# Performance work log

Hardware: AMD Instinct MI355X
Metric: run time of the kernel (lower is better)

The kernel has to match this reference:

```python
"""Hybrid bidirectional encoder trunk: DEPTH layers applied with the same weights to two request groups.

Inputs:
  x_prompt   (BATCH, SEQ, D_MODEL)          mem_prompt (BATCH, 256, D_MODEL)
  x_sample   (DEC_BATCH, DEC_SEQ, D_MODEL)  mem_sample (DEC_BATCH, 256, D_MODEL)
  + learned parameters (stacked over layers).
Outputs: (y_prompt (BATCH, SEQ, D_MODEL), y_sample (DEC_BATCH, DEC_SEQ, D_MODEL)).

Even layers: [MLA | GQA(qk-norm, 2-D axial rotary)] parallel head groups.
Odd layers:  [2-D neighbourhood attention | differential attention] parallel head groups.
Every layer: mixer -> cross-attention into memory tokens -> squared-ReLU MLP, all pre-RMSNorm.
"""
import math
import jax, jax.numpy as jnp
from jax import lax
import numpy as np

D_MODEL = 2048
BATCH = 8
SEQ = 4096
DEPTH = 4
DEC_BATCH = 4
DEC_SEQ = 4096

GRID_W = 64
Q_BLOCK = 128
HEAD_DIM = 128
ROPE_THETA = 10000.0
EPS = 1e-6
N_EVEN = (DEPTH + 1) // 2
N_ODD = DEPTH // 2
MLA_HEADS = 8
MLA_Q_LORA = 512
MLA_KV_LORA = 512
MLA_NOPE = 128
MLA_ROPE = 64
MLA_V = 128
GQA_HEADS = 8
GQA_KV_HEADS = 2
NA_HEADS = 8
NA_WIN_H = 8
NA_WIN_W = 16
DIFF_HEADS = 4
DIFF_V = 2 * HEAD_DIM
MEM_LEN = 256
MEM_HEADS = 4
D_FF = 4 * D_MODEL

AB_SPLITS = [MLA_Q_LORA, MLA_KV_LORA, MLA_ROPE, GQA_HEADS * HEAD_DIM,
             GQA_KV_HEADS * HEAD_DIM, GQA_KV_HEADS * HEAD_DIM]
CD_SPLITS = [NA_HEADS * HEAD_DIM] * 3 + [DIFF_HEADS * 2 * HEAD_DIM] * 2 + [DIFF_HEADS * DIFF_V]
AB_IN = sum(AB_SPLITS)
CD_IN = sum(CD_SPLITS)
MIX_AB = MLA_HEADS * MLA_V + GQA_HEADS * HEAD_DIM
MIX_CD = NA_HEADS * HEAD_DIM + DIFF_HEADS * DIFF_V


def rms_norm(x, g):
    xf = x.astype(jnp.float32)
    y = xf * lax.rsqrt(jnp.mean(xf * xf, axis=-1, keepdims=True) + EPS)
    return (y * g.astype(jnp.float32)).astype(x.dtype)


def rope_cos_sin(pos, dim):
    inv = ROPE_THETA ** (-jnp.arange(0, dim, 2, dtype=jnp.float32) / dim)
    ang = pos.astype(jnp.float32)[:, None] * inv[None, :]
    return jnp.cos(ang)[None, :, None, :], jnp.sin(ang)[None, :, None, :]


def apply_rope(x, cs):
    cos, sin = cs
    x1, x2 = jnp.split(x.astype(jnp.float32), 2, axis=-1)
    return jnp.concatenate([x1 * cos - x2 * sin, x2 * cos + x1 * sin], axis=-1).astype(x.dtype)


def axial_rope(x, cs_row, cs_col):
    half = x.shape[-1] // 2
    return jnp.concatenate([apply_rope(x[..., :half], cs_row), apply_rope(x[..., half:], cs_col)], axis=-1)


def sweep_query_blocks(fn, *qs):
    b, s = qs[0].shape[:2]
    nb = s // Q_BLOCK
    blocked = tuple(jnp.moveaxis(q.reshape(b, nb, Q_BLOCK, *q.shape[2:]), 1, 0) for q in qs)
    out = lax.map(lambda a: fn(a[0], *a[1:]), (jnp.arange(nb),) + blocked)
    return jnp.moveaxis(out, 0, 1).reshape(b, s, *out.shape[3:])


def dense_attention(q, k, v, scale):
    def block(i, qb):
        s = jnp.einsum('bqhgd,bkhd->bhgqk', qb, k).astype(jnp.float32) * scale
        p = jax.nn.softmax(s, axis=-1).astype(v.dtype)
        return jnp.einsum('bhgqk,bkhd->bqhgd', p, v)
    return sweep_query_blocks(block, q)


def mla_mixer(c_q, c_kv, k_rope, q_norm, w_q_b, kv_norm, w_kv_b, cs_rope):
    b, s, _ = c_q.shape
    q = (rms_norm(c_q, q_norm) @ w_q_b).reshape(b, s, MLA_HEADS, MLA_NOPE + MLA_ROPE)
    q = jnp.concatenate([q[..., :MLA_NOPE], apply_rope(q[..., MLA_NOPE:], cs_rope)], axis=-1)
    kv = (rms_norm(c_kv, kv_norm) @ w_kv_b).reshape(b, s, MLA_HEADS, MLA_NOPE + MLA_V)
    k_r = apply_rope(k_rope[:, :, None, :], cs_rope)
    k = jnp.concatenate([kv[..., :MLA_NOPE], jnp.broadcast_to(k_r, (b, s, MLA_HEADS, MLA_ROPE))], axis=-1)
    o = dense_attention(q[:, :, :, None, :], k, kv[..., MLA_NOPE:], (MLA_NOPE + MLA_ROPE) ** -0.5)
    return o.reshape(b, s, MLA_HEADS * MLA_V)


def gqa_mixer(q, k, v, q_norm, k_norm, cs_row, cs_col):
    b, s, _ = q.shape
    g = GQA_HEADS // GQA_KV_HEADS
    q = axial_rope(rms_norm(q.reshape(b, s, GQA_HEADS, HEAD_DIM), q_norm), cs_row, cs_col)
    k = axial_rope(rms_norm(k.reshape(b, s, GQA_KV_HEADS, HEAD_DIM), k_norm), cs_row, cs_col)
    v = v.reshape(b, s, GQA_KV_HEADS, HEAD_DIM)
    o = dense_attention(q.reshape(b, s, GQA_KV_HEADS, g, HEAD_DIM), k, v, HEAD_DIM ** -0.5)
    return o.reshape(b, s, GQA_HEADS * HEAD_DIM)


def neighbourhood_mixer(q, k, v, rpb):
    b, s, _ = q.shape
    rows = s // GRID_W
    kh = min(NA_WIN_H, rows)
    kw = NA_WIN_W
    rows_per_block = Q_BLOCK // GRID_W
    band = min(kh + rows_per_block - 1, rows)
    q = q.reshape(b, s, NA_HEADS, HEAD_DIM)
    k_grid = k.reshape(b, rows, GRID_W, NA_HEADS, HEAD_DIM)
    v_grid = v.reshape(b, rows, GRID_W, NA_HEADS, HEAD_DIM)
    key_col = jnp.tile(jnp.arange(GRID_W), band)
    key_row_local = jnp.repeat(jnp.arange(band), GRID_W)
    q_local = jnp.arange(Q_BLOCK)

    def block(i, qb):
        r0 = i * rows_per_block
        qr = r0 + q_local // GRID_W
        qc = q_local % GRID_W
        sr = jnp.clip(qr - kh // 2, 0, rows - kh)
        sc = jnp.clip(qc - kw // 2, 0, GRID_W - kw)
        b0 = jnp.clip(r0 - kh // 2, 0, rows - band)
        kb = lax.dynamic_slice_in_dim(k_grid, b0, band, axis=1).reshape(b, band * GRID_W, NA_HEADS, HEAD_DIM)
        vb = lax.dynamic_slice_in_dim(v_grid, b0, band, axis=1).reshape(b, band * GRID_W, NA_HEADS, HEAD_DIM)
        kr = b0 + key_row_local
        inside = ((kr[None, :] >= sr[:, None]) & (kr[None, :] < sr[:, None] + kh)
                  & (key_col[None, :] >= sc[:, None]) & (key_col[None, :] < sc[:, None] + kw))
        dr = jnp.clip(kr[None, :] - qr[:, None] + NA_WIN_H - 1, 0, 2 * NA_WIN_H - 2)
        dc = jnp.clip(key_col[None, :] - qc[:, None] + NA_WIN_W - 1, 0, 2 * NA_WIN_W - 2)
        bias = rpb[:, dr, dc].astype(jnp.float32)
        sco = jnp.einsum('bqhd,bkhd->bhqk', qb, kb).astype(jnp.float32) * HEAD_DIM ** -0.5 + bias[None]
        sco = jnp.where(inside[None, None], sco, -jnp.inf)
        p = jax.nn.softmax(sco, axis=-1).astype(vb.dtype)
        return jnp.einsum('bhqk,bkhd->bqhd', p, vb)

    o = sweep_query_blocks(block, q)
    return o.reshape(b, s, NA_HEADS * HEAD_DIM)


def diff_mixer(q, k, v, lam_p, subln, lambda_init, cs):
    b, s, _ = q.shape
    q = apply_rope(q.reshape(b, s, 2 * DIFF_HEADS, HEAD_DIM), cs).reshape(b, s, DIFF_HEADS, 2, HEAD_DIM)
    k = apply_rope(k.reshape(b, s, 2 * DIFF_HEADS, HEAD_DIM), cs).reshape(b, s, DIFF_HEADS, 2, HEAD_DIM)
    v = v.reshape(b, s, DIFF_HEADS, DIFF_V)
    lp = lam_p.astype(jnp.float32)
    lam = jnp.exp(jnp.sum(lp[0] * lp[1])) - jnp.exp(jnp.sum(lp[2] * lp[3])) + lambda_init

    def block(i, qb):
        sco = jnp.einsum('bqhcd,bkhcd->bchqk', qb, k).astype(jnp.float32) * HEAD_DIM ** -0.5
        p = jax.nn.softmax(sco, axis=-1)
        w = (p[:, 0] - lam * p[:, 1]).astype(v.dtype)
        return jnp.einsum('bhqk,bkhd->bqhd', w, v)

    o = sweep_query_blocks(block, q)
    o = rms_norm(o, subln) * (1.0 - lambda_init)
    return o.reshape(b, s, DIFF_HEADS * DIFF_V)


def memory_cross_attention(h, mem, mem_norm, w_q, w_kv, w_o):
    b, s, _ = h.shape
    m = rms_norm(mem, mem_norm)
    q = (h @ w_q).reshape(b, s, MEM_HEADS, HEAD_DIM)
    kv = (m @ w_kv).reshape(b, mem.shape[1], 2, MEM_HEADS, HEAD_DIM)
    sco = jnp.einsum('bqhd,bkhd->bhqk', q, kv[:, :, 0]).astype(jnp.float32) * HEAD_DIM ** -0.5
    p = jax.nn.softmax(sco, axis=-1).astype(h.dtype)
    o = jnp.einsum('bhqk,bkhd->bqhd', p, kv[:, :, 1]).reshape(b, s, MEM_HEADS * HEAD_DIM)
    return o @ w_o


def run_trunk(x, mem, p):
    b, s, _ = x.shape
    t = jnp.arange(s)
    cs_1d = rope_cos_sin(t, HEAD_DIM)
    cs_mla = rope_cos_sin(t, MLA_ROPE)
    cs_row = rope_cos_sin(t // GRID_W, HEAD_DIM // 2)
    cs_col = rope_cos_sin(t % GRID_W, HEAD_DIM // 2)
    ab_idx = np.cumsum(AB_SPLITS)[:-1].tolist()
    cd_idx = np.cumsum(CD_SPLITS)[:-1].tolist()
    for layer in range(DEPTH):
        j = layer // 2
        h = rms_norm(x, p['norm_mix'][layer])
        if layer % 2 == 0:
            c_q, c_kv, k_rope, gq, gk, gv = jnp.split(h @ p['w_in_ab'][j], ab_idx, axis=-1)
            o_a = mla_mixer(c_q, c_kv, k_rope, p['mla_q_norm'][j], p['w_q_b'][j],
                            p['mla_kv_norm'][j], p['w_kv_b'][j], cs_mla)
            o_b = gqa_mixer(gq, gk, gv, p['gqa_q_norm'][j], p['gqa_k_norm'][j], cs_row, cs_col)
            x = x + jnp.concatenate([o_a, o_b], axis=-1) @ p['w_out_ab'][j]
        else:
            nq, nk, nv, dq, dk, dv = jnp.split(h @ p['w_in_cd'][j], cd_idx, axis=-1)
            lambda_init = 0.8 - 0.6 * math.exp(-0.3 * layer)
            o_c = neighbourhood_mixer(nq, nk, nv, p['na_rpb'][j])
            o_d = diff_mixer(dq, dk, dv, p['diff_lambda'][j], p['diff_subln'][j], lambda_init, cs_1d)
            x = x + jnp.concatenate([o_c, o_d], axis=-1) @ p['w_out_cd'][j]
        h = rms_norm(x, p['norm_xattn'][layer])
        x = x + memory_cross_attention(h, mem, p['norm_mem'][layer], p['w_xq'][layer],
                                       p['w_xkv'][layer], p['w_xo'][layer])
        h = rms_norm(x, p['norm_mlp'][layer])
        x = x + jnp.square(jax.nn.relu(h @ p['w_up'][layer])) @ p['w_down'][layer]
    return rms_norm(x, p['final_norm'])


def setup_inputs(seed: int = 0) -> dict:
    key = jax.random.key(seed)
    k = jax.random.split(key, 27)

    def nrm(i, shape, scale):
        return jax.random.normal(k[i], shape, jnp.float32) * scale

    def gain(i, shape):
        return 1.0 + nrm(i, shape, 0.02)

    D = D_MODEL
    return {
        "x_prompt": nrm(0, (BATCH, SEQ, D), 1.0),
        "x_sample": nrm(1, (DEC_BATCH, DEC_SEQ, D), 1.0),
        "mem_prompt": nrm(2, (BATCH, MEM_LEN, D), 1.0),
        "mem_sample": nrm(3, (DEC_BATCH, MEM_LEN, D), 1.0),
        "norm_mix": gain(4, (DEPTH, D)),
        "w_in_ab": nrm(5, (N_EVEN, D, AB_IN), D ** -0.5),
        "mla_q_norm": gain(6, (N_EVEN, MLA_Q_LORA)),
        "w_q_b": nrm(7, (N_EVEN, MLA_Q_LORA, MLA_HEADS * (MLA_NOPE + MLA_ROPE)), MLA_Q_LORA ** -0.5),
        "mla_kv_norm": gain(8, (N_EVEN, MLA_KV_LORA)),
        "w_kv_b": nrm(9, (N_EVEN, MLA_KV_LORA, MLA_HEADS * (MLA_NOPE + MLA_V)), MLA_KV_LORA ** -0.5),
        "gqa_q_norm": gain(10, (N_EVEN, HEAD_DIM)),
        "gqa_k_norm": gain(11, (N_EVEN, HEAD_DIM)),
        "w_out_ab": nrm(12, (N_EVEN, MIX_AB, D), MIX_AB ** -0.5),
        "w_in_cd": nrm(13, (N_ODD, D, CD_IN), D ** -0.5),
        "na_rpb": nrm(14, (N_ODD, NA_HEADS, 2 * NA_WIN_H - 1, 2 * NA_WIN_W - 1), 0.02),
        "diff_lambda": nrm(15, (N_ODD, 4, HEAD_DIM), 0.1),
        "diff_subln": gain(16, (N_ODD, DIFF_V)),
        "w_out_cd": nrm(17, (N_ODD, MIX_CD, D), MIX_CD ** -0.5),
        "norm_xattn": gain(18, (DEPTH, D)),
        "norm_mem": gain(19, (DEPTH, D)),
        "w_xq": nrm(20, (DEPTH, D, MEM_HEADS * HEAD_DIM), D ** -0.5),
        "w_xkv": nrm(21, (DEPTH, D, 2 * MEM_HEADS * HEAD_DIM), D ** -0.5),
        "w_xo": nrm(22, (DEPTH, MEM_HEADS * HEAD_DIM, D), (MEM_HEADS * HEAD_DIM) ** -0.5),
        "norm_mlp": gain(23, (DEPTH, D)),
        "w_up": nrm(24, (DEPTH, D, D_FF), D ** -0.5),
        "w_down": nrm(25, (DEPTH, D_FF, D), D_FF ** -0.5),
        "final_norm": gain(26, (D,)),
    }


def reference(x_prompt, x_sample, mem_prompt, mem_sample, norm_mix, w_in_ab, mla_q_norm, w_q_b,
              mla_kv_norm, w_kv_b, gqa_q_norm, gqa_k_norm, w_out_ab, w_in_cd, na_rpb, diff_lambda,
              diff_subln, w_out_cd, norm_xattn, norm_mem, w_xq, w_xkv, w_xo, norm_mlp, w_up, w_down,
              final_norm):
    params = dict(norm_mix=norm_mix, w_in_ab=w_in_ab, mla_q_norm=mla_q_norm, w_q_b=w_q_b,
                  mla_kv_norm=mla_kv_norm, w_kv_b=w_kv_b, gqa_q_norm=gqa_q_norm, gqa_k_norm=gqa_k_norm,
                  w_out_ab=w_out_ab, w_in_cd=w_in_cd, na_rpb=na_rpb, diff_lambda=diff_lambda,
                  diff_subln=diff_subln, w_out_cd=w_out_cd, norm_xattn=norm_xattn, norm_mem=norm_mem,
                  w_xq=w_xq, w_xkv=w_xkv, w_xo=w_xo, norm_mlp=norm_mlp, w_up=w_up, w_down=w_down,
                  final_norm=final_norm)
    y_prompt = run_trunk(x_prompt, mem_prompt, params)
    y_sample = run_trunk(x_sample, mem_sample, params)
    return (y_prompt, y_sample)
```

## Files before the change

kernel.hip:

```cpp
#include <hip/hip_runtime.h>
#include <cstdio>
#include <cstdint>

#define LAS __attribute__((address_space(3)))
#define GAS __attribute__((address_space(1)))
typedef unsigned short bf16;
typedef short bf16x8 __attribute__((ext_vector_type(8)));
typedef short s16x4 __attribute__((ext_vector_type(4)));
typedef float f32x4 __attribute__((ext_vector_type(4)));
typedef float f32x2 __attribute__((ext_vector_type(2)));
typedef float f32x16 __attribute__((ext_vector_type(16)));
typedef unsigned u32x4 __attribute__((ext_vector_type(4)));
typedef unsigned u32x2 __attribute__((ext_vector_type(2)));

constexpr int DM = 2048, SEQ = 4096, NSEQ = 12, T = NSEQ * SEQ  , T_PROMPT = 8 * SEQ;
constexpr int DEPTH = 4, MEMLEN = 256, TM = NSEQ * MEMLEN  ;
constexpr int AB_IN = 2624, AB_PAD = 2816, CD_IN = 6144, DFF = 8192;
constexpr int MLP_CHUNK = 16384, N_MLP_CHUNKS = T / MLP_CHUNK;
constexpr float EPS = 1e-6f;

__device__ __forceinline__ unsigned cvt_pk_bf16(float lo, float hi) { unsigned r; asm volatile("v_cvt_pk_bf16_f32 %0, %1, %2" : "=v"(r) : "v"(lo), "v"(hi)); return r; }
__device__ __forceinline__ float bf2f(unsigned short b) { return __builtin_bit_cast(float, ((unsigned)b) << 16); }
__device__ __forceinline__ float bflo(unsigned w) { return __builtin_bit_cast(float, w << 16); }
__device__ __forceinline__ float bfhi(unsigned w) { return __builtin_bit_cast(float, w & 0xffff0000u); }
__device__ __forceinline__ int lane_id_fresh() { int l; asm volatile("v_mbcnt_lo_u32_b32 %0, -1, 0\n\tv_mbcnt_hi_u32_b32 %0, -1, %0" : "=v"(l)); return l; }
template <int XOR> __device__ __forceinline__ float swz_xor(float v) { return __builtin_bit_cast(float, __builtin_amdgcn_ds_swizzle(__builtin_bit_cast(int, v), (XOR << 10) | 0x1f)); }
__device__ __forceinline__ float wave_sum(float v) {
    v += swz_xor<1>(v); v += swz_xor<2>(v); v += swz_xor<4>(v); v += swz_xor<8>(v); v += swz_xor<16>(v);
    auto rr = __builtin_amdgcn_permlane32_swap(__float_as_uint(v), __float_as_uint(v), false, false);
    return __uint_as_float(rr[0]) + __uint_as_float(rr[1]);
}
__device__ __forceinline__ float other_half(float v, bool lower) {
    auto rr = __builtin_amdgcn_permlane32_swap(__float_as_uint(v), __float_as_uint(v), false, false);
    return lower ? __uint_as_float(rr[1]) : __uint_as_float(rr[0]);
}

namespace pg8 {
constexpr int BM = 256, BK = 64, HALF = 128, HTB = HALF * BK * 2, STAGE_BYTES = 8 * HTB, NXCD = 8, WGM = 8;
__host__ __device__ __forceinline__ int lds_byte(int r, int c) { const int st = (r >> 4) * 2 + (c >> 5), rr = r & 15, cc = c & 31, ob = rr * 64 + cc * 2; return st * 1024 + (ob ^ (((ob >> 9) & 1) << 5)); }
__host__ __device__ __forceinline__ void stage_rc(int b, int& R, int& C) { const int st = b / 1024, sb = b % 1024, swz = sb ^ (((sb >> 9) & 1) << 5); R = (st >> 1) * 16 + swz / 64; C = (st & 1) * 32 + (swz % 64) / 2; }
__host__ __device__ __forceinline__ int perm32(int rho) { const int n = rho >> 4, i = rho & 15; return 8 * (i >> 2) + 4 * n + (i & 3); }

struct Unit { int pm, pn; };
struct Gemm { const bf16* A; const bf16* Bt; int M, N, K, lda, ldb; };

struct StaticOrder {
    int nM, nN, nwg, G, c;
    __device__ void init(int M, int N, int G_, int c_) { nM = M / BM; nN = N / BM; nwg = nM * nN; G = G_; c = c_; }
    __device__ bool next(int i, Unit& u) const {
        const long L = (long)i * G + c; if (L >= nwg) return false;
        int wgid = (int)L; { const int q = nwg / NXCD, r = nwg % NXCD, xcd = wgid % NXCD, off = wgid / NXCD; wgid = (xcd < r ? xcd * (q + 1) : r * (q + 1) + (xcd - r) * q) + off; }
        const int nig = WGM * nN, gid = wgid / nig, fm = gid * WGM, gsz = (nM - fm) < WGM ? (nM - fm) : WGM;
        u.pm = fm + ((wgid % nig) % gsz); u.pn = (wgid % nig) / gsz; return true;
    }
};

template <int ACT  > struct EpiBf16 {
    static constexpr bool PERM = true;
    bf16* O; int ldc; int split_cols; size_t split_stride;
    __device__ __forceinline__ void operator()(const f32x4 (&acc)[2][2][4][2], const Unit& u, int wr, int wc, int fr, int fq) const {
        const int row0 = u.pm * BM + wr * 64 + fr; int colt = u.pn * BM; bf16* base = O;
        if (split_cols) { const int t = colt / split_cols; base += (size_t)t * split_stride; colt -= t * split_cols; }
        const int col0 = colt + wc * 32 + 8 * fq;
#pragma unroll
        for (int ai = 0; ai < 2; ++ai)
#pragma unroll
            for (int m = 0; m < 4; ++m) { bf16* rowp = base + (size_t)(row0 + ai * HALF + m * 16) * ldc + col0;
#pragma unroll
                for (int bj = 0; bj < 2; ++bj) { f32x4 v0 = acc[ai][bj][m][0], v1 = acc[ai][bj][m][1];
                    if (ACT == 2) {
#pragma unroll
                        for (int j = 0; j < 4; ++j) { const float a = fmaxf(v0[j], 0.f), b = fmaxf(v1[j], 0.f); v0[j] = a * a; v1[j] = b * b; } }
                    u32x4 w; w.x = cvt_pk_bf16(v0[0], v0[1]); w.y = cvt_pk_bf16(v0[2], v0[3]); w.z = cvt_pk_bf16(v1[0], v1[1]); w.w = cvt_pk_bf16(v1[2], v1[3]);
                    *(u32x4*)(rowp + bj * HALF) = w; } }
    }
};
struct EpiResid {
    static constexpr bool PERM = false;
    float* C; int ldc;
    __device__ __forceinline__ void operator()(const f32x4 (&acc)[2][2][4][2], const Unit& u, int wr, int wc, int fr, int fq) const {
        const int row0 = u.pm * BM + wr * 64 + fr, col0 = u.pn * BM + wc * 32 + 4 * fq;
#pragma unroll
        for (int ai = 0; ai < 2; ++ai)
#pragma unroll
            for (int m = 0; m < 4; ++m) { float* rowp = C + (size_t)(row0 + ai * HALF + m * 16) * ldc + col0;
                f32x4 c[2][2];
#pragma unroll
                for (int bj = 0; bj < 2; ++bj)
#pragma unroll
                    for (int n = 0; n < 2; ++n) c[bj][n] = *(const f32x4*)(rowp + bj * HALF + n * 16);
#pragma unroll
                for (int bj = 0; bj < 2; ++bj)
#pragma unroll
                    for (int n = 0; n < 2; ++n) *(f32x4*)(rowp + bj * HALF + n * 16) = c[bj][n] + acc[ai][bj][m][n];
                asm volatile("" ::: "memory"); }
    }
};

template <class Epi>
__device__ __forceinline__ void gemm_phase(LAS unsigned char* lds, const Gemm g, const StaticOrder& S, const Epi& E, int wid) {
    const int lane = lane_id_fresh(), tid = wid * 64 + lane, wr = wid >> 2, wc = wid & 3, fr = lane & 15, fq = lane >> 4;
    const int K = g.K, nt = K / BK;
    unsigned voffA[2], voffB[2];
#pragma unroll
    for (int i = 0; i < 2; ++i) { int R, C; stage_rc(tid * 16 + i * 8192, R, C); const int Rb = Epi::PERM ? ((R & ~31) + perm32(R & 31)) : R;
        voffA[i] = (unsigned)(R * g.lda + C) * 2u; voffB[i] = (unsigned)(Rb * g.ldb + C) * 2u; }
    const size_t kstep = (size_t)(BK * 2);
    const size_t hstepA = (size_t)HALF * g.lda * 2, hstepB = (size_t)HALF * g.ldb * 2;
    const size_t tstepA = 2 * hstepA, tstepB = 2 * hstepB;
    const unsigned ldsw = (unsigned)wid * 1024u;
    const int aoff = lds_byte(wr * 64 + fr, fq * 8), boff = lds_byte(wc * 32 + fr, fq * 8);
#define PG8_SA(b, h) (((b) * 2 + (h)) * HTB)
#define PG8_SB(b, h) ((4 + (b) * 2 + (h)) * HTB)
#define PG8_STAGE(bufoff, gbase, voff) do { _Pragma("unroll") for (int _i = 0; _i < 2; ++_i) \
        __builtin_amdgcn_global_load_lds((const unsigned*)((const char*)(gbase) + (voff)[_i]), (LAS unsigned*)(lds + (bufoff) + ldsw + _i * 8192), 16, 0, 0); } while (0)
#define PG8_LDA(dst, b, h) do { _Pragma("unroll") for (int m = 0; m < 4; ++m) _Pragma("unroll") for (int k = 0; k < 2; ++k) dst[m][k] = *(const LAS bf16x8*)(lds + PG8_SA(b, h) + aoff + m * 2048 + k * 1024); } while (0)
#define PG8_LDB(dst, b, h) do { _Pragma("unroll") for (int n = 0; n < 2; ++n) _Pragma("unroll") for (int k = 0; k < 2; ++k) dst[n][k] = *(const LAS bf16x8*)(lds + PG8_SB(b, h) + boff + n * 2048 + k * 1024); } while (0)
#define PG8_MMA(ai, bj, At, Bt) do { __builtin_amdgcn_s_setprio(1); _Pragma("unroll") for (int m = 0; m < 4; ++m) _Pragma("unroll") for (int n = 0; n < 2; ++n) _Pragma("unroll") for (int k = 0; k < 2; ++k) \
        acc[ai][bj][m][n] = __builtin_amdgcn_mfma_f32_16x16x32_bf16(Bt[n][k], At[m][k], acc[ai][bj][m][n], 0, 0, 0); __builtin_amdgcn_s_setprio(0); } while (0)
#define PG8_WAIT_V(n) asm volatile("s_waitcnt vmcnt(" #n ")" ::: "memory")
#define PG8_WAIT_L(n) asm volatile("s_waitcnt lgkmcnt(" #n ")" ::: "memory")
#define PG8_BAR __builtin_amdgcn_s_barrier()
#define PG8_SCHED __builtin_amdgcn_sched_barrier(0)
    Unit cur, nxt; int ui = 0;
    if (!S.next(0, cur)) return;
    f32x4 acc[2][2][4][2];
#pragma unroll
    for (int a = 0; a < 2; ++a)
#pragma unroll
        for (int b = 0; b < 2; ++b)
#pragma unroll
            for (int m = 0; m < 4; ++m)
#pragma unroll
                for (int n = 0; n < 2; ++n) acc[a][b][m][n] = (f32x4){0.f, 0.f, 0.f, 0.f};
    bf16x8 At[4][2], B0[2][2], B1[2][2];
    const char* cA = (const char*)g.A + (size_t)cur.pm * tstepA; const char* cB = (const char*)g.Bt + (size_t)cur.pn * tstepB;
    PG8_STAGE(PG8_SB(0, 0), cB, voffB); PG8_STAGE(PG8_SB(0, 1), cB + hstepB, voffB); PG8_STAGE(PG8_SA(0, 0), cA, voffA); PG8_STAGE(PG8_SA(0, 1), cA + hstepA, voffA);
    if (wr == 1) PG8_BAR;
    PG8_WAIT_V(2); PG8_BAR;
    PG8_STAGE(PG8_SB(1, 0), cB + kstep, voffB); PG8_STAGE(PG8_SA(1, 0), cA + kstep, voffA); PG8_STAGE(PG8_SB(1, 1), cB + hstepB + kstep, voffB);
    PG8_WAIT_V(6); PG8_BAR;
    for (;;) {
        const bool has_next = S.next(ui + 1, nxt);
        const char* nA = has_next ? (const char*)g.A + (size_t)nxt.pm * tstepA : cA; const char* nB = has_next ? (const char*)g.Bt + (size_t)nxt.pn * tstepB : cB;
        for (int t = 0; t < nt; t += 2) {
            const bool last = (t == nt - 2);
            const char* a1 = cA + (size_t)(t + 1) * kstep;
            const char* a2 = last ? nA : cA + (size_t)(t + 2) * kstep; const char* b2 = last ? nB : cB + (size_t)(t + 2) * kstep;
            const char* a3 = a2 + kstep; const char* b3 = b2 + kstep;
            PG8_LDB(B0, 0, 0); PG8_LDB(B1, 0, 1); PG8_SCHED; PG8_LDA(At, 0, 0); PG8_STAGE(PG8_SA(1, 1), a1 + hstepA, voffA);
            PG8_WAIT_V(8); PG8_WAIT_L(0); PG8_BAR; PG8_MMA(0, 0, At, B0); PG8_MMA(0, 1, At, B1); PG8_BAR; PG8_SCHED;
            PG8_LDA(At, 0, 1); PG8_STAGE(PG8_SB(0, 0), b2, voffB); PG8_STAGE(PG8_SB(0, 1), b2 + hstepB, voffB); PG8_STAGE(PG8_SA(0, 0), a2, voffA);
            PG8_WAIT_V(8); PG8_WAIT_L(0); PG8_BAR; PG8_MMA(1, 0, At, B0); PG8_MMA(1, 1, At, B1); PG8_BAR; PG8_SCHED;
            PG8_LDB(B0, 1, 0); PG8_LDB(B1, 1, 1); PG8_SCHED; PG8_LDA(At, 1, 0); PG8_STAGE(PG8_SA(0, 1), a2 + hstepA, voffA);
            PG8_WAIT_V(8); PG8_WAIT_L(0); PG8_BAR; PG8_MMA(0, 0, At, B0); PG8_MMA(0, 1, At, B1); PG8_BAR; PG8_SCHED;
            PG8_LDA(At, 1, 1); PG8_STAGE(PG8_SB(1, 0), b3, voffB); PG8_STAGE(PG8_SB(1, 1), b3 + hstepB, voffB); PG8_STAGE(PG8_SA(1, 0), a3, voffA);
            PG8_WAIT_V(8); PG8_WAIT_L(0); PG8_BAR; PG8_MMA(1, 0, At, B0); PG8_MMA(1, 1, At, B1); PG8_BAR; PG8_SCHED;
        }
        if (wr == 0) PG8_BAR;
        E(acc, cur, wr, wc, fr, fq);
        if (!has_next) break;
#pragma unroll
        for (int a = 0; a < 2; ++a)
#pragma unroll
            for (int b = 0; b < 2; ++b)
#pragma unroll
                for (int m = 0; m < 4; ++m)
#pragma unroll
                    for (int n = 0; n < 2; ++n) acc[a][b][m][n] = (f32x4){0.f, 0.f, 0.f, 0.f};
        cur = nxt; cA = nA; cB = nB; ++ui;
        if (wr == 1) PG8_BAR;
    }
    PG8_WAIT_V(0);
    PG8_BAR;
#undef PG8_SA
#undef PG8_SB
#undef PG8_STAGE
#undef PG8_LDA
#undef PG8_LDB
#undef PG8_MMA
#undef PG8_WAIT_V
#undef PG8_WAIT_L
#undef PG8_BAR
#undef PG8_SCHED
}
}

namespace att {
#define SBAR() __builtin_amdgcn_sched_barrier(0)
constexpr int SHM_V = 64 * 128 * 2;
__device__ __forceinline__ int crow(int r, int hi) { return (r & 3) + 8 * (r >> 2) + 4 * hi; }
template <int DQK> struct Cfg {
    static constexpr int KP = DQK * 2, SHM_K = 64 * KP, OFF_K = 2 * SHM_V, OFF_WS = OFF_K + 2 * SHM_K, NPARK = (DQK == 192 ? 6 : 0), NREG = DQK / 16 - NPARK, OFF_QS = OFF_WS + 8 * 256, TOTAL = OFF_QS + 8 * 1024 * NPARK;
    static constexpr float SCALE = (DQK == 192) ? 0.07216878364870322f : 0.08838834764831845f;
    static constexpr float C = SCALE * 1.4426950408889634f;
};
constexpr float THR = 8.f;

template <int DQK>
__device__ __forceinline__ void partialSM(f32x16& p0, f32x16& p1, float& m_reg, float& mn, float& alpha) {
    constexpr float C = Cfg<DQK>::C, SCALE = Cfg<DQK>::SCALE;
    float pmax = p0[0];
#pragma unroll
    for (int r = 1; r < 16; ++r) pmax = fmaxf(pmax, p0[r]);
#pragma unroll
    for (int r = 0; r < 16; ++r) pmax = fmaxf(pmax, p1[r]);
    { auto rr = __builtin_amdgcn_permlane32_swap(__float_as_uint(pmax), __float_as_uint(pmax), false, false);
      pmax = fmaxf(__uint_as_float(rr[0]), __uint_as_float(rr[1])); }
    if (__builtin_expect(__all(pmax - m_reg <= THR / SCALE), 1)) { mn = m_reg; alpha = 1.f; }
    else { mn = fmaxf(m_reg, pmax); alpha = __builtin_amdgcn_exp2f((m_reg - mn) * C); m_reg = mn; }
    const float mnC = -mn * C;
#pragma unroll
    for (int r = 0; r < 16; ++r) p0[r] = fmaf(p0[r], C, mnC);
#pragma unroll
    for (int r = 0; r < 16; ++r) p1[r] = fmaf(p1[r], C, mnC);
#pragma unroll
    for (int r = 0; r < 16; ++r) p0[r] = __builtin_amdgcn_exp2f(p0[r]);
}
__device__ __forceinline__ void finishSM(f32x16& p0, f32x16& p1, float alpha, float& l_reg, bf16x8& pa0, bf16x8& pa1, bf16x8& pa2, bf16x8& pa3) {
#pragma unroll
    for (int r = 0; r < 16; ++r) p1[r] = __builtin_amdgcn_exp2f(p1[r]);
    float ps = 0;
#pragma unroll
    for (int r = 0; r < 16; ++r) ps += p0[r];
#pragma unroll
    for (int r = 0; r < 16; ++r) ps += p1[r];
    { auto rr = __builtin_amdgcn_permlane32_swap(__float_as_uint(ps), __float_as_uint(ps), false, false);
      ps = __uint_as_float(rr[0]) + __uint_as_float(rr[1]); }
    l_reg = l_reg * alpha + ps;
#define PK4(P, BASE, OUT) do { unsigned a0 = cvt_pk_bf16(P[BASE + 0], P[BASE + 1]), a1 = cvt_pk_bf16(P[BASE + 2], P[BASE + 3]);   \
    unsigned b0 = cvt_pk_bf16(P[BASE + 4], P[BASE + 5]), b1 = cvt_pk_bf16(P[BASE + 6], P[BASE + 7]);                              \
    auto r0 = __builtin_amdgcn_permlane32_swap(a0, b0, false, false); auto r1 = __builtin_amdgcn_permlane32_swap(a1, b1, false, false); \
    u32x4 w = {r0[0], r1[0], r0[1], r1[1]}; OUT = __builtin_bit_cast(bf16x8, w); } while (0)
    PK4(p0, 0, pa0); PK4(p0, 8, pa1); PK4(p1, 0, pa2); PK4(p1, 8, pa3);
#undef PK4
}
#define KSWZ(KP, row, colB) ((row) * (KP) + ((colB) ^ (((row) & 7) << 4)))
template <int DQK>
__device__ __forceinline__ void qkt(f32x16& p0, f32x16& p1, const LAS char* Ks, const bf16x8* qr, const LAS char* Qs, int r32, int hi) {
    constexpr int KP = Cfg<DQK>::KP;
    p0 = f32x16{}; p1 = f32x16{};
#pragma unroll
    for (int d0 = 0; d0 < DQK / 16; ++d0) { const int cb = (d0 * 16 + hi * 8) * 2;
        const bf16x8 b0 = *(const LAS bf16x8*)(Ks + KSWZ(KP, r32, cb));
        const bf16x8 b1 = *(const LAS bf16x8*)(Ks + KSWZ(KP, 32 + r32, cb));
        bf16x8 q;
        if (d0 < Cfg<DQK>::NREG) q = qr[d0]; else q = *(const LAS bf16x8*)(Qs + (d0 - Cfg<DQK>::NREG) * 1024);
        p0 = __builtin_amdgcn_mfma_f32_32x32x16_bf16(b0, q, p0, 0, 0, 0);
        p1 = __builtin_amdgcn_mfma_f32_32x32x16_bf16(b1, q, p1, 0, 0, 0); }
}
__device__ __forceinline__ int v_st(int k, int c) { const int kk = (k & ~0xC) | ((k & 4) << 1) | ((k & 8) >> 1); return ((kk >> 3) * 4 + (c >> 5)) * 512 + ((kk & 7) * 32 + (c & 31)) * 2; }
__device__ __forceinline__ int v_rd_base(int lane) { return ((lane & 3) << 3) | (((lane >> 2) & 3) << 6) | (((lane >> 4) & 1) << 5) | (((lane >> 5) & 1) << 8); }
constexpr int v_rd_off(int d0, int ks, int half) { return d0 * 512 + ks * 4096 + half * 2048; }
template <int OFF> __device__ __forceinline__ s16x4 tr_read(int vb) {
    s16x4 r; asm volatile("ds_read_b64_tr_b16 %0, %1 offset:%2" : "=&v"(r) : "v"(vb), "i"(OFF) : "memory"); return r;
}
template <int D0> __device__ __forceinline__ void pv_one(f32x16& od, int vb, bf16x8 pa0, bf16x8 pa1, bf16x8 pa2, bf16x8 pa3) {
    const s16x4 l0 = tr_read<v_rd_off(D0, 0, 0)>(vb), h0 = tr_read<v_rd_off(D0, 0, 1)>(vb), l1 = tr_read<v_rd_off(D0, 1, 0)>(vb), h1 = tr_read<v_rd_off(D0, 1, 1)>(vb);
    const s16x4 l2 = tr_read<v_rd_off(D0, 2, 0)>(vb), h2 = tr_read<v_rd_off(D0, 2, 1)>(vb), l3 = tr_read<v_rd_off(D0, 3, 0)>(vb), h3 = tr_read<v_rd_off(D0, 3, 1)>(vb);
    asm volatile("s_waitcnt lgkmcnt(0)" ::: "memory"); SBAR();
#define PKV(L, H) (bf16x8){L[0], L[1], L[2], L[3], H[0], H[1], H[2], H[3]}
    od = __builtin_amdgcn_mfma_f32_32x32x16_bf16(pa0, PKV(l0, h0), od, 0, 0, 0);
    od = __builtin_amdgcn_mfma_f32_32x32x16_bf16(pa1, PKV(l1, h1), od, 0, 0, 0);
    od = __builtin_amdgcn_mfma_f32_32x32x16_bf16(pa2, PKV(l2, h2), od, 0, 0, 0);
    od = __builtin_amdgcn_mfma_f32_32x32x16_bf16(pa3, PKV(l3, h3), od, 0, 0, 0);
#undef PKV
}
__device__ __forceinline__ void pv_d0(f32x16* o, int vb, bf16x8 pa0, bf16x8 pa1, bf16x8 pa2, bf16x8 pa3) {
    pv_one<0>(o[0], vb, pa0, pa1, pa2, pa3); pv_one<1>(o[1], vb, pa0, pa1, pa2, pa3); pv_one<2>(o[2], vb, pa0, pa1, pa2, pa3); pv_one<3>(o[3], vb, pa0, pa1, pa2, pa3);
}
__device__ __forceinline__ void store_o(const f32x16* o, float l_reg, LAS float* li_l, LAS char* lds, bf16* Ob, int ldo, int wid, int lane, int r32, int hi) {
    if (hi == 0) li_l[r32] = l_reg;
    asm volatile("s_waitcnt lgkmcnt(0)" ::: "memory");
    float rli[16];
#pragma unroll
    for (int r = 0; r < 16; ++r) rli[r] = __builtin_amdgcn_rcpf(li_l[crow(r, hi)]);
    LAS unsigned short* slab = (LAS unsigned short*)(lds + wid * 8192);
#pragma unroll
    for (int r = 0; r < 16; ++r) { const int orow = crow(r, hi);
#pragma unroll
        for (int d0 = 0; d0 < 4; ++d0) slab[orow * 128 + d0 * 32 + r32] = (unsigned short)(cvt_pk_bf16(o[d0][r] * rli[r], 0.f) & 0xffffu); }
    asm volatile("s_waitcnt lgkmcnt(0)" ::: "memory");
#pragma unroll
    for (int i = 0; i < 8; ++i) { const int id = i * 64 + lane, row = id >> 4, c16 = id & 15;
        const u32x4 w = *(const LAS u32x4*)((LAS char*)slab + row * 256 + c16 * 16);
        *(u32x4*)(Ob + (unsigned)(wid * 32 + row) * (unsigned)ldo + c16 * 8) = w; }
}

template <int DQK, int SDEPTH>
__device__ __forceinline__ void dense_unit(const bf16* __restrict__ Qb, int ldq, const bf16* __restrict__ Kh, int ldk, const bf16* __restrict__ K2h, int ldk2,
                                           const bf16* __restrict__ Vh, int ldv, bf16* __restrict__ Ob, int ldo, int seq, LAS char* lds, int wid) {
    using CF = Cfg<DQK>; constexpr int KP = CF::KP, SHM_K = CF::SHM_K, ND0 = DQK / 16;
    const int lane = lane_id_fresh(), tid = wid * 64 + lane, r32 = lane & 31, hi = lane >> 5;
    LAS char* V_lds = lds; LAS char* K_lds = lds + CF::OFF_K;
    LAS float* ws = (LAS float*)(lds + CF::OFF_WS) + wid * 64; LAS float* li_l = ws; LAS float* al_l = ws + 32;
    float m_reg = -1e30f, l_reg = 0; f32x16 o[4] = {}; bf16x8 qr[CF::NREG];
    const LAS char* Qs = lds + CF::OFF_QS + wid * (1024 * CF::NPARK) + lane * 16;
    { const unsigned qo = (unsigned)(wid * 32 + r32) * (unsigned)ldq + hi * 8;
#pragma unroll
      for (int d0 = 0; d0 < CF::NREG; ++d0) qr[d0] = *(const bf16x8*)(Qb + qo + d0 * 16);
      if constexpr (CF::NPARK > 0) {
#pragma unroll
          for (int d0 = CF::NREG; d0 < ND0; ++d0) { const bf16x8 t = *(const bf16x8*)(Qb + qo + d0 * 16); *(LAS bf16x8*)((LAS char*)Qs + (d0 - CF::NREG) * 1024) = t; } } }
    const int sr = tid >> 4, sc = (tid & 15) * 8, vst0 = v_st(sr, sc), vst1 = v_st(32 + sr, sc);
    const int kst0 = KSWZ(KP, sr, sc * 2), kst1 = KSWZ(KP, 32 + sr, sc * 2);
    const int kr2 = tid >> 3, c2 = (tid & 7) * 8, kst2 = KSWZ(KP, kr2, (128 + c2) * 2);
    const unsigned vo = (unsigned)sr * (unsigned)ldv + sc, ko = (unsigned)sr * (unsigned)ldk + sc, k2o = (unsigned)kr2 * (unsigned)ldk2 + c2;
    const int vb0 = (int)(unsigned)(uintptr_t)V_lds + v_rd_base(lane);
    struct { bf16x8 vs0, vs1, ks0, ks1, k2; } sr_[SDEPTH];
#define SLOAD(i, k0) do { const bf16* Vt_ = Vh + (size_t)(k0) * ldv; const bf16* Kt_ = Kh + (size_t)(k0) * ldk; \
    sr_[i].vs0 = *(const bf16x8*)(Vt_ + vo); sr_[i].vs1 = *(const bf16x8*)(Vt_ + (size_t)32 * ldv + vo); \
    sr_[i].ks0 = *(const bf16x8*)(Kt_ + ko); sr_[i].ks1 = *(const bf16x8*)(Kt_ + (size_t)32 * ldk + ko); \
    if constexpr (DQK == 192) sr_[i].k2 = *(const bf16x8*)(K2h + (size_t)(k0) * ldk2 + k2o); } while (0)
#define SWRITE(b, i) do { *(LAS bf16x8*)(V_lds + (b) * SHM_V + vst0) = sr_[i].vs0; *(LAS bf16x8*)(V_lds + (b) * SHM_V + vst1) = sr_[i].vs1; \
    *(LAS bf16x8*)(K_lds + (b) * SHM_K + kst0) = sr_[i].ks0; *(LAS bf16x8*)(K_lds + (b) * SHM_K + kst1) = sr_[i].ks1; \
    if constexpr (DQK == 192) *(LAS bf16x8*)(K_lds + (b) * SHM_K + kst2) = sr_[i].k2; } while (0)
#define SWAIT() do { if constexpr (SDEPTH == 1) asm volatile("s_waitcnt vmcnt(0)" ::: "memory"); else if constexpr (DQK == 192) asm volatile("s_waitcnt vmcnt(5)" ::: "memory"); else asm volatile("s_waitcnt vmcnt(4)" ::: "memory"); } while (0)
#define RESC(a) do { if (__any((a) < 1.f)) { if (hi == 0) al_l[r32] = (a); asm volatile("s_waitcnt lgkmcnt(0)" ::: "memory"); \
    _Pragma("unroll") for (int d = 0; d < 4; ++d) _Pragma("unroll") for (int r = 0; r < 16; ++r) o[d][r] *= al_l[crow(r, hi)]; } } while (0)
    f32x16 pA0, pA1, pB0, pB1; float mnA, mnB, alA, alB; bf16x8 pa0, pa1, pa2, pa3; const int NT = seq / 64;
    constexpr int SE = 0, SO = SDEPTH - 1;
    __syncthreads();
    SLOAD(SE, 0); asm volatile("s_waitcnt vmcnt(0)" ::: "memory"); SWRITE(0, SE); __syncthreads();
    qkt<DQK>(pA0, pA1, K_lds, qr, Qs, r32, hi); partialSM<DQK>(pA0, pA1, m_reg, mnA, alA);
    SLOAD(SO, 64); if constexpr (SDEPTH == 2) { if (2 < NT) SLOAD(SE, 128); }
    SWAIT(); SWRITE(1, SO); __syncthreads();
    for (int j = 1; j + 1 < NT; j += 2) {
        SBAR(); qkt<DQK>(pB0, pB1, K_lds + SHM_K, qr, Qs, r32, hi);
        finishSM(pA0, pA1, alA, l_reg, pa0, pa1, pa2, pa3); SBAR();
        SLOAD(SO, (j + SDEPTH) * 64); SBAR();
        pv_d0(o, vb0, pa0, pa1, pa2, pa3); partialSM<DQK>(pB0, pB1, m_reg, mnB, alB);
        __syncthreads(); SWAIT(); SWRITE(0, SE);
        RESC(alB); __syncthreads();
        SBAR(); qkt<DQK>(pA0, pA1, K_lds, qr, Qs, r32, hi);
        finishSM(pB0, pB1, alB, l_reg, pa0, pa1, pa2, pa3); SBAR();
        if (SDEPTH == 1 || j + 3 < NT) SLOAD(SE, (j + 1 + SDEPTH) * 64); SBAR();
        pv_d0(o, vb0 + SHM_V, pa0, pa1, pa2, pa3); partialSM<DQK>(pA0, pA1, m_reg, mnA, alA);
        __syncthreads(); SWAIT(); SWRITE(1, SO);
        RESC(alA); __syncthreads();
    }
    SBAR(); qkt<DQK>(pB0, pB1, K_lds + SHM_K, qr, Qs, r32, hi);
    finishSM(pA0, pA1, alA, l_reg, pa0, pa1, pa2, pa3); SBAR();
    pv_d0(o, vb0, pa0, pa1, pa2, pa3); partialSM<DQK>(pB0, pB1, m_reg, mnB, alB);
    __syncthreads(); RESC(alB);
    finishSM(pB0, pB1, alB, l_reg, pa0, pa1, pa2, pa3); SBAR();
    pv_d0(o, vb0 + SHM_V, pa0, pa1, pa2, pa3);
    __syncthreads();
    store_o(o, l_reg, li_l, lds, Ob, ldo, wid, lane, r32, hi);
#undef SLOAD
#undef SWRITE
#undef SWAIT
}

constexpr int NA_OFF_K = SHM_V, NA_OFF_RPB = 65536, NA_OFF_WS = 65536 + 2048, NA_TOTAL = NA_OFF_WS + 8 * 256;
__device__ __forceinline__ int clampi(int v, int lo, int hi) { return v < lo ? lo : (v > hi ? hi : v); }
__device__ __forceinline__ void na_unit(const bf16* __restrict__ Qb, int ldq, const bf16* __restrict__ Kseq, const bf16* __restrict__ Vseq, int ldk,
                                        bf16* __restrict__ Ob, int ldo, int r0, const float* __restrict__ rpb_h, LAS char* lds, int wid) {
    constexpr int KP = 256;
    const int lane = lane_id_fresh(), tid = wid * 64 + lane, r32 = lane & 31, hi = lane >> 5;
    LAS char* V_lds = lds; LAS char* K_lds = lds + NA_OFF_K; LAS float* rpb_l = (LAS float*)(lds + NA_OFF_RPB);
    LAS float* ws = (LAS float*)(lds + NA_OFF_WS) + wid * 64; LAS float* li_l = ws; LAS float* al_l = ws + 32;
    float m_reg = -1e30f, l_reg = 0; f32x16 o[4] = {}; bf16x8 qr[8];
    { const unsigned qo = (unsigned)(wid * 32 + r32) * (unsigned)ldq + hi * 8;
#pragma unroll
      for (int d0 = 0; d0 < 8; ++d0) qr[d0] = *(const bf16x8*)(Qb + qo + d0 * 16); }
    const int sr = tid >> 4, sc = (tid & 15) * 8, vst0 = v_st(sr, sc), vst1 = v_st(32 + sr, sc);
    const int kst0 = KSWZ(KP, sr, sc * 2), kst1 = KSWZ(KP, 32 + sr, sc * 2);
    const unsigned ko = (unsigned)sr * (unsigned)ldk + sc;
    const int vb0 = (int)(unsigned)(uintptr_t)V_lds + v_rd_base(lane);
    const int kr_lo = clampi(r0 - 4, 0, 56), kr_hi = clampi(r0 + 3 - 4, 0, 56) + 8;
    const int qrw = r0 + (wid >> 1), srw = clampi(qrw - 4, 0, 56);
    const int qc = (wid & 1) * 32 + r32, scq = clampi(qc - 8, 0, 48);
    __syncthreads();
    if (tid < 465) rpb_l[tid] = rpb_h[tid] * 11.313708498984761f;
    for (int kr = kr_lo; kr < kr_hi; ++kr) {
        const bf16* Kt = Kseq + (size_t)(kr * 64) * ldk; const bf16* Vt = Vseq + (size_t)(kr * 64) * ldk;
        const bf16x8 v0 = *(const bf16x8*)(Vt + ko), v1 = *(const bf16x8*)(Vt + (size_t)32 * ldk + ko), k0 = *(const bf16x8*)(Kt + ko), k1 = *(const bf16x8*)(Kt + (size_t)32 * ldk + ko);
        __syncthreads();
        *(LAS bf16x8*)(V_lds + vst0) = v0; *(LAS bf16x8*)(V_lds + vst1) = v1; *(LAS bf16x8*)(K_lds + kst0) = k0; *(LAS bf16x8*)(K_lds + kst1) = k1;
        __syncthreads();
        if (kr >= srw && kr < srw + 8) {
            f32x16 p0, p1; float mn, al; bf16x8 pa0, pa1, pa2, pa3;
            qkt<128>(p0, p1, K_lds, qr, nullptr, r32, hi);
            const LAS float* bt = rpb_l + (kr - qrw + 7) * 31 + (15 - qc);
#pragma unroll
            for (int r = 0; r < 16; ++r) { const int kc = crow(r, hi); const bool in = (kc >= scq) && (kc < scq + 16); const float b = bt[in ? kc : qc]; p0[r] = in ? p0[r] + b : -1e30f; }
#pragma unroll
            for (int r = 0; r < 16; ++r) { const int kc = 32 + crow(r, hi); const bool in = (kc >= scq) && (kc < scq + 16); const float b = bt[in ? kc : qc]; p1[r] = in ? p1[r] + b : -1e30f; }
            partialSM<128>(p0, p1, m_reg, mn, al);
            RESC(al);
            finishSM(p0, p1, al, l_reg, pa0, pa1, pa2, pa3); SBAR();
            pv_d0(o, vb0, pa0, pa1, pa2, pa3);
        }
    }
    __syncthreads();
    store_o(o, l_reg, li_l, lds, Ob, ldo, wid, lane, r32, hi);
}
#undef RESC
}

constexpr size_t MiB = 1u << 20;
constexpr size_t WS_CTL = 0, CTL_ZERO_BYTES = 1 * MiB;
constexpr size_t WS_TAB_MLA = 1 * MiB;
constexpr size_t WS_TAB_1D = 2 * MiB;
constexpr size_t WS_MN = 8 * MiB;
constexpr size_t WS_MKV = 20 * MiB;
constexpr size_t WS_WB = 32 * MiB;
constexpr size_t WB_IN = 0, WB_QB = 24 * MiB, WB_KVB = 26 * MiB, WB_OUT = 28 * MiB, WB_XQ = 36 * MiB, WB_XKV = 38 * MiB, WB_XO = 42 * MiB, WB_UP = 44 * MiB, WB_DOWN = 76 * MiB;
constexpr size_t WS_H = 144 * MiB;
constexpr size_t WS_BIG = 336 * MiB;
constexpr size_t BIG_PROJ = 0, BIG_Q = 264 * MiB, BIG_KV = 408 * MiB;
constexpr size_t BIG_SPLIT = 96 * MiB;
constexpr size_t BIG_XQ = 0, BIG_XO = 48 * MiB;
constexpr size_t BIG_U = 0;
constexpr size_t WS_END = WS_BIG + 600 * MiB;
constexpr int CW_BAR = 4096;

constexpr int RING_BYTES = 135168, MISC_OFF = RING_BYTES + 320, PTR_OFF = RING_BYTES + 1024, LDS_BYTES = 147456;
static_assert(att::Cfg<192>::TOTAL <= RING_BYTES && att::NA_TOTAL <= RING_BYTES && pg8::STAGE_BYTES <= RING_BYTES, "LDS map");

#define XB_TMO      128
#define XB_XCNT(j)  (256  + 64 * (j))
#define XB_XSUB(j)  (1280 + 64 * (j))
#define XB_XGEN(j)  (2304 + 64 * (j))
#define XB_TOP      3328
#define XB_TOPGEN   3392
#define XCD_BAR_WORDS 3456
#define XB_SPIN_CAP (1u << 18)
__device__ __forceinline__ unsigned xb_ld(unsigned* p)              { return __hip_atomic_load(p, __ATOMIC_RELAXED, __HIP_MEMORY_SCOPE_AGENT); }
__device__ __forceinline__ unsigned xb_add(unsigned* p, unsigned v) { return __hip_atomic_fetch_add(p, v, __ATOMIC_RELAXED, __HIP_MEMORY_SCOPE_AGENT); }
__device__ __forceinline__ unsigned xb_xcc_id() { return (unsigned)__builtin_amdgcn_s_getreg((3 << 11) | 20) & 0xFu; }
#define XB_SPIN(cond, bar) do { unsigned _sp = 0; while (cond) { __builtin_amdgcn_s_sleep(1); \
    if ((++_sp & 255u) == 0u) { if (xb_ld(&(bar)[XB_TMO])) break; if (_sp > XB_SPIN_CAP) { atomicAdd(&(bar)[XB_TMO], 1u); break; } } } } while (0)
struct XcdBarrier { unsigned* bar; unsigned x; volatile LAS unsigned* st; };
__device__ __forceinline__ XcdBarrier xcd_barrier_post(unsigned* bar, volatile LAS unsigned* st, int wave) {
    XcdBarrier b; b.bar = bar; b.x = xb_xcc_id(); b.st = st;
    if (wave == 0 && lane_id_fresh() == 0) (void)xb_add(&bar[XB_XCNT(b.x)], 1u);
    return b;
}
__device__ __forceinline__ void xcd_barrier_complete(unsigned* bar, unsigned x, unsigned& nloc, unsigned& nx) {
    const unsigned G = gridDim.x * gridDim.y * gridDim.z;
    unsigned sum, cnt, mine, sp = 0u;
    for (;;) {
        sum = 0u; cnt = 0u; mine = 0u;
#pragma unroll
        for (unsigned j = 0; j < 16; ++j) { const unsigned c = xb_ld(&bar[XB_XCNT(j)]); sum += c; cnt += (c > 0u) ? 1u : 0u; mine = (j == x) ? c : mine; }
        if (sum == G) break;
        __builtin_amdgcn_s_sleep(1);
        if ((++sp & 255u) == 0u) { if (xb_ld(&bar[XB_TMO])) break; if (sp > XB_SPIN_CAP) { atomicAdd(&bar[XB_TMO], 1u); break; } }
    }
    nloc = mine > 0u ? mine : 1u; nx = cnt > 0u ? cnt : 1u;
}
__device__ __forceinline__ void xcd_barrier(const XcdBarrier& b, int wave) {
    asm volatile("s_waitcnt vmcnt(0)" ::: "memory");
    __syncthreads();
    if (wave == 0 && lane_id_fresh() == 0) {
        unsigned long long bar_i = (unsigned long long)(uintptr_t)b.bar; asm volatile("" : "+s"(bar_i));
        unsigned* bar = (unsigned*)(GAS unsigned*)(uintptr_t)bar_i;
        __builtin_amdgcn_s_waitcnt(0);
        unsigned nloc = b.st[0], nx = b.st[1];
        if (nloc == 0u) { xcd_barrier_complete(bar, b.x, nloc, nx); b.st[0] = nloc; b.st[1] = nx; }
        const unsigned old = xb_add(&bar[XB_XSUB(b.x)], 1u);
        const unsigned gen = old / nloc;
        if (old + 1u == (gen + 1u) * nloc) {
            __builtin_amdgcn_fence(__ATOMIC_RELEASE, "agent");
            asm volatile("s_waitcnt vmcnt(0)" ::: "memory");
            const unsigned og = xb_add(&bar[XB_TOP], 1u);
            const unsigned tg = og / nx;
            if (og + 1u == (tg + 1u) * nx) xb_add(&bar[XB_TOPGEN], 1u);
            else XB_SPIN(xb_ld(&bar[XB_TOPGEN]) == tg, bar);
            __builtin_amdgcn_fence(__ATOMIC_ACQUIRE, "agent");
            xb_add(&bar[XB_XGEN(b.x)], 1u);
            asm volatile("s_waitcnt vmcnt(0)" ::: "memory");
        } else {
            XB_SPIN(xb_ld(&bar[XB_XGEN(b.x)]) == gen, bar);
            __builtin_amdgcn_fence(__ATOMIC_ACQUIRE, "agent");
            asm volatile("s_waitcnt vmcnt(0)" ::: "memory");
        }
    }
    __syncthreads();
}

#define LDS_WAIT() asm volatile("s_waitcnt lgkmcnt(0)" ::: "memory")
__device__ __forceinline__ void transpose_item(const float* W, int K, int N, bf16* WT, LAS float* scr, int item, int lane) {
    const int nblk = N / 32, kb = item / nblk, nb = item % nblk, k0 = 64 * kb, n0 = 32 * nb;
#pragma unroll 8
    for (int i = 0; i < 32; ++i) { const int kk = 2 * i + (lane >> 5); scr[kk * 33 + (lane & 31)] = W[(size_t)(k0 + kk) * N + n0 + (lane & 31)]; }
    LDS_WAIT(); asm volatile("" ::: "memory");
    const int c = lane & 7;
#pragma unroll
    for (int j = 0; j < 4; ++j) { const int n = (lane >> 3) + 8 * j; const LAS float* s = scr + (8 * c) * 33 + n;
        u32x4 o; o.x = cvt_pk_bf16(s[0 * 33], s[1 * 33]); o.y = cvt_pk_bf16(s[2 * 33], s[3 * 33]); o.z = cvt_pk_bf16(s[4 * 33], s[5 * 33]); o.w = cvt_pk_bf16(s[6 * 33], s[7 * 33]);
        *(u32x4*)(WT + (size_t)(n0 + n) * K + k0 + 8 * c) = o; }
    LDS_WAIT(); asm volatile("" ::: "memory");
}
__device__ __forceinline__ void convert_matrix(const float* W, int K, int N, bf16* WT, LAS float* scr, int gw, int NGW, int lane) {
    const int nitems = (K / 64) * (N / 32);
    for (int it = gw; it < nitems; it += NGW) transpose_item(W, K, N, WT, scr, it, lane);
}
__device__ __forceinline__ void norm_row_2048(const float* xrow, const float* g, bf16* orow, float* copy, int lane) {
    const f32x4* xr = (const f32x4*)xrow + lane;
    f32x4 v[8]; float s = 0.f;
#pragma unroll
    for (int j = 0; j < 8; ++j) { v[j] = xr[64 * j]; s += (v[j].x * v[j].x + v[j].y * v[j].y) + (v[j].z * v[j].z + v[j].w * v[j].w); }
    const float rstd = 1.f / sqrtf(wave_sum(s) * (1.f / 2048.f) + EPS);
    if (copy) {
#pragma unroll
        for (int j = 0; j < 8; ++j) ((f32x4*)copy + lane)[64 * j] = v[j]; }
    u32x2* o8 = (u32x2*)orow + lane;
#pragma unroll
    for (int j = 0; j < 8; ++j) { const f32x4 gg = ((const f32x4*)g + lane)[64 * j]; u32x2 w; w.x = cvt_pk_bf16(v[j].x * rstd * gg.x, v[j].y * rstd * gg.y); w.y = cvt_pk_bf16(v[j].z * rstd * gg.z, v[j].w * rstd * gg.w); o8[64 * j] = w; }
}
__device__ __forceinline__ void final_norm_row(float* xrow, const float* g, int lane) {
    f32x4* xr = (f32x4*)xrow + lane;
    f32x4 v[8]; float s = 0.f;
#pragma unroll
    for (int j = 0; j < 8; ++j) { v[j] = xr[64 * j]; s += (v[j].x * v[j].x + v[j].y * v[j].y) + (v[j].z * v[j].z + v[j].w * v[j].w); }
    const float rstd = 1.f / sqrtf(wave_sum(s) * (1.f / 2048.f) + EPS);
#pragma unroll
    for (int j = 0; j < 8; ++j) { const f32x4 gg = ((const f32x4*)g + lane)[64 * j]; xr[64 * j] = v[j] * rstd * gg; }
}
__device__ __forceinline__ void even_row_fix(bf16* row, int pos, const float* qn, const float* kvn, const float* gqn, const float* gkn, const float* tab_mla, int lane) {
    const float* cosm = tab_mla; const float* sinm = tab_mla + 4096 * 32;
#pragma unroll
    for (int part = 0; part < 2; ++part) {
        u32x4* p = (u32x4*)(row + part * 512) + lane; const u32x4 w = *p; const float* g = (part ? kvn : qn) + lane * 8;
        float x[8] = {bflo(w.x), bfhi(w.x), bflo(w.y), bfhi(w.y), bflo(w.z), bfhi(w.z), bflo(w.w), bfhi(w.w)};
        float s = 0.f;
#pragma unroll
        for (int e = 0; e < 8; ++e) s += x[e] * x[e];
        const float rstd = 1.f / sqrtf(wave_sum(s) * (1.f / 512.f) + EPS);
        const f32x4 g0 = *(const f32x4*)g, g1 = *(const f32x4*)(g + 4);
        u32x4 o; o.x = cvt_pk_bf16(x[0] * rstd * g0.x, x[1] * rstd * g0.y); o.y = cvt_pk_bf16(x[2] * rstd * g0.z, x[3] * rstd * g0.w);
        o.z = cvt_pk_bf16(x[4] * rstd * g1.x, x[5] * rstd * g1.y); o.w = cvt_pk_bf16(x[6] * rstd * g1.z, x[7] * rstd * g1.w);
        *p = o;
    }
    { bf16* p = row + 1024 + lane; const float x = bf2f(*p); const float y = other_half(x, lane < 32); const int f = lane & 31;
      const float c = cosm[pos * 32 + f], s = sinm[pos * 32 + f];
      const float r = (lane < 32) ? (x * c - y * s) : (x * c + y * s);
      *p = (bf16)(cvt_pk_bf16(r, 0.f) & 0xffffu); }
    const int prow = pos >> 6, pcol = pos & 63;
    const int e0 = 2 * lane, f0 = e0 & 31; const int tp = (e0 < 64) ? prow : pcol;
    const float c0 = cosm[tp * 32 + f0], s0 = sinm[tp * 32 + f0], c1 = cosm[tp * 32 + f0 + 1], s1 = sinm[tp * 32 + f0 + 1];
    const bool first = ((e0 & 32) == 0);
#pragma unroll 2
    for (int h = 0; h < 10; ++h) {
        unsigned* p = (unsigned*)(row + (h < 8 ? 1088 + h * 128 : 2112 + (h - 8) * 128)) + lane; const unsigned w = *p; const float* g = (h < 8 ? gqn : gkn) + e0;
        float x0 = bflo(w), x1 = bfhi(w);
        const float rstd = 1.f / sqrtf(wave_sum(x0 * x0 + x1 * x1) * (1.f / 128.f) + EPS);
        x0 = x0 * rstd * g[0]; x1 = x1 * rstd * g[1];
        const float y0 = swz_xor<16>(x0), y1 = swz_xor<16>(x1);
        const float r0 = first ? (x0 * c0 - y0 * s0) : (x0 * c0 + y0 * s0);
        const float r1 = first ? (x1 * c1 - y1 * s1) : (x1 * c1 + y1 * s1);
        *p = cvt_pk_bf16(r0, r1);
    }
}
__device__ __forceinline__ void mla_q_rope_row(bf16* row, int pos, const float* tab_mla, int lane) {
    const int h = lane >> 3, s4 = (lane & 7) * 4;
    u32x2* p1 = (u32x2*)(row + h * 192 + 128 + s4); u32x2* p2 = (u32x2*)(row + h * 192 + 160 + s4);
    const u32x2 w1 = *p1, w2 = *p2;
    const f32x4 c = *(const f32x4*)(tab_mla + pos * 32 + s4), s = *(const f32x4*)(tab_mla + 4096 * 32 + pos * 32 + s4);
    const float x1[4] = {bflo(w1.x), bfhi(w1.x), bflo(w1.y), bfhi(w1.y)}, x2[4] = {bflo(w2.x), bfhi(w2.x), bflo(w2.y), bfhi(w2.y)};
    float a[4], b[4];
#pragma unroll
    for (int e = 0; e < 4; ++e) { a[e] = x1[e] * c[e] - x2[e] * s[e]; b[e] = x2[e] * c[e] + x1[e] * s[e]; }
    u32x2 o1, o2; o1.x = cvt_pk_bf16(a[0], a[1]); o1.y = cvt_pk_bf16(a[2], a[3]); o2.x = cvt_pk_bf16(b[0], b[1]); o2.y = cvt_pk_bf16(b[2], b[3]);
    *p1 = o1; *p2 = o2;
}
__device__ __forceinline__ void rope1d_row(bf16* row, int pos, const float* tab_1d, int lane) {
    const int h = lane >> 3, s8 = (lane & 7) * 8;
    u32x4* p1 = (u32x4*)(row + h * 128 + s8); u32x4* p2 = (u32x4*)(row + h * 128 + 64 + s8);
    const u32x4 w1 = *p1, w2 = *p2;
    const float* ct = tab_1d + pos * 64 + s8; const float* st = tab_1d + 4096 * 64 + pos * 64 + s8;
    const f32x4 c0 = *(const f32x4*)ct, c1 = *(const f32x4*)(ct + 4), s0 = *(const f32x4*)st, s1 = *(const f32x4*)(st + 4);
    const float c[8] = {c0.x, c0.y, c0.z, c0.w, c1.x, c1.y, c1.z, c1.w}, s[8] = {s0.x, s0.y, s0.z, s0.w, s1.x, s1.y, s1.z, s1.w};
    const float x1[8] = {bflo(w1.x), bfhi(w1.x), bflo(w1.y), bfhi(w1.y), bflo(w1.z), bfhi(w1.z), bflo(w1.w), bfhi(w1.w)};
    const float x2[8] = {bflo(w2.x), bfhi(w2.x), bflo(w2.y), bfhi(w2.y), bflo(w2.z), bfhi(w2.z), bflo(w2.w), bfhi(w2.w)};
    float a[8], b[8];
#pragma unroll
    for (int e = 0; e < 8; ++e) { a[e] = x1[e] * c[e] - x2[e] * s[e]; b[e] = x2[e] * c[e] + x1[e] * s[e]; }
    u32x4 o1, o2; o1.x = cvt_pk_bf16(a[0], a[1]); o1.y = cvt_pk_bf16(a[2], a[3]); o1.z = cvt_pk_bf16(a[4], a[5]); o1.w = cvt_pk_bf16(a[6], a[7]);
    o2.x = cvt_pk_bf16(b[0], b[1]); o2.y = cvt_pk_bf16(b[2], b[3]); o2.z = cvt_pk_bf16(b[4], b[5]); o2.w = cvt_pk_bf16(b[6], b[7]);
    *p1 = o1; *p2 = o2;
}
__device__ __forceinline__ void diff_combine_row(const bf16* oc, bf16* out, float lam, float post, const float* subln, int lane) {
    const f32x4 g = *(const f32x4*)(subln + lane * 4);
#pragma unroll
    for (int h = 0; h < 4; ++h) {
        const u32x2 w0 = *((const u32x2*)(oc + h * 512) + lane), w1 = *((const u32x2*)(oc + h * 512 + 256) + lane);
        float d[4] = {bflo(w0.x) - lam * bflo(w1.x), bfhi(w0.x) - lam * bfhi(w1.x), bflo(w0.y) - lam * bflo(w1.y), bfhi(w0.y) - lam * bfhi(w1.y)};
        const float rstd = 1.f / sqrtf(wave_sum((d[0] * d[0] + d[1] * d[1]) + (d[2] * d[2] + d[3] * d[3])) * (1.f / 256.f) + EPS);
        u32x2 o; o.x = cvt_pk_bf16(d[0] * rstd * g.x * post, d[1] * rstd * g.y * post); o.y = cvt_pk_bf16(d[2] * rstd * g.z * post, d[3] * rstd * g.w * post);
        *((u32x2*)(out + h * 256) + lane) = o;
    }
}
__device__ __forceinline__ void sincos_d(double a, double& sn, double& cs) {
    const double k = __builtin_rint(a * 0.15915494309189533577);
    const double r = __builtin_fma(-k, 6.283185307179586476925, a) - k * 2.4492935982947064e-16 * 0.0;
    const double r2 = r * r;
    double s = -1.0 / 51090942171709440000.0;
    s = s * r2 + 1.0 / 121645100408832000.0; s = s * r2 - 1.0 / 355687428096000.0; s = s * r2 + 1.0 / 1307674368000.0; s = s * r2 - 1.0 / 6227020800.0;
    s = s * r2 + 1.0 / 39916800.0; s = s * r2 - 1.0 / 362880.0; s = s * r2 + 1.0 / 5040.0; s = s * r2 - 1.0 / 120.0; s = s * r2 + 1.0 / 6.0; s = s * r2 - 1.0;
    sn = -s * r;
    double c = 1.0 / 1124000727777607680000.0;
    c = c * r2 - 1.0 / 2432902008176640000.0; c = c * r2 + 1.0 / 6402373705728000.0; c = c * r2 - 1.0 / 20922789888000.0; c = c * r2 + 1.0 / 87178291200.0;
    c = c * r2 - 1.0 / 479001600.0; c = c * r2 + 1.0 / 3628800.0; c = c * r2 - 1.0 / 40320.0; c = c * r2 + 1.0 / 720.0; c = c * r2 - 1.0 / 24.0; c = c * r2 + 0.5; c = c * r2 - 1.0;
    cs = -c;
}

__device__ __forceinline__ void* ld_ptr(LAS unsigned long long* P, int i) {
    const unsigned long long v = P[i];
    const unsigned lo = __builtin_amdgcn_readfirstlane((unsigned)v), hi = __builtin_amdgcn_readfirstlane((unsigned)(v >> 32));
    return (void*)(GAS void*)(uintptr_t)(((unsigned long long)hi << 32) | lo);
}
struct Args { const float* in[27]; float* out; unsigned char* ws; int ph_lo, ph_hi; };
enum { I_XP = 0, I_XS, I_MP, I_MS, I_NORM_MIX, I_W_IN_AB, I_MLA_QN, I_W_QB, I_MLA_KVN, I_W_KVB, I_GQA_QN, I_GQA_KN, I_W_OUT_AB, I_W_IN_CD, I_RPB, I_DLAM, I_SUBLN, I_W_OUT_CD,
       I_NORM_XA, I_NORM_MEM, I_W_XQ, I_W_XKV, I_W_XO, I_NORM_MLP, I_W_UP, I_W_DOWN, I_FINAL };

__global__ void __launch_bounds__(512, 2) fwd(Args args) {
    extern __shared__ __attribute__((aligned(16))) unsigned char lds_raw[];
    LAS unsigned char* lds = (LAS unsigned char*)lds_raw;
    volatile LAS unsigned* MISC = (volatile LAS unsigned*)(lds + MISC_OFF);
    const int tid0 = threadIdx.x, wave = __builtin_amdgcn_readfirstlane(tid0 >> 6);
    const int G = gridDim.x; const int bx = blockIdx.x; const int vcu = (G % 8 == 0) ? (bx % 8) * (G / 8) + bx / 8 : bx;
    const int gw = vcu * 8 + wave, NGW = G * 8;
    for (int u = tid0; u < (LDS_BYTES - RING_BYTES) / 4; u += 512) ((LAS unsigned*)(lds + RING_BYTES))[u] = 0u;
    __syncthreads();
    LAS unsigned long long* PTRS = (LAS unsigned long long*)(lds + PTR_OFF);
    if (tid0 == 0) {
#pragma unroll
        for (int i = 0; i < 27; ++i) PTRS[i] = (unsigned long long)(uintptr_t)args.in[i];
        PTRS[27] = (unsigned long long)(uintptr_t)args.out; PTRS[28] = (unsigned long long)(uintptr_t)args.ws;
    }
    const int lo = args.ph_lo, hi = args.ph_hi; int ph = 0;
    __syncthreads();
#define INP(i) ((const float*)ld_ptr(PTRS, (i)))
#define WSP ((unsigned char*)ld_ptr(PTRS, 28))
#define XP ((float*)ld_ptr(PTRS, 27))
    XcdBarrier bar = xcd_barrier_post((unsigned*)(WSP + WS_CTL) + CW_BAR, MISC + 8, wave);
#ifndef PH_MASK
#define PH_MASK 0xffffffffu
#endif
#define PEN(k) (((PH_MASK) >> (k)) & 1u)
#define PH_ON (ph >= lo && ph < hi)
#define PH_LANE const int lane = lane_id_fresh(), tid = wave * 64 + lane; (void)tid; (void)lane
#define PH_END do { if (ph >= lo && ph + 1 < hi) xcd_barrier(bar, wave); ++ph; } while (0)

#define X XP
#define H ((bf16*)(WSP + WS_H))
#define BIG (WSP + WS_BIG)
#define WB (WSP + WS_WB)
#define tab_mla ((float*)(WSP + WS_TAB_MLA))
#define tab_1d ((float*)(WSP + WS_TAB_1D))
#define MN ((bf16*)(WSP + WS_MN))
#define MKV ((bf16*)(WSP + WS_MKV))
    LAS float* scr = (LAS float*)(lds + wave * 16384);

    if (PH_ON && PEN(0)) { PH_LANE;
        const int gt = vcu * 512 + tid, NT_ = G * 512;
        for (int i = gt; i < 4096 * 32; i += NT_) { const int pos = i >> 5, f = i & 31; double inv = 1.0; for (int k = 0; k < f; ++k) inv *= 0.7498942093324558273;
            const float ang = (float)pos * (float)inv; double sn, cs; sincos_d((double)ang, sn, cs); tab_mla[i] = (float)cs; tab_mla[4096 * 32 + i] = (float)sn; }
        for (int i = gt; i < 4096 * 64; i += NT_) { const int pos = i >> 6, f = i & 63; double inv = 1.0; for (int k = 0; k < f; ++k) inv *= 0.8659643233600653524;
            const float ang = (float)pos * (float)inv; double sn, cs; sincos_d((double)ang, sn, cs); tab_1d[i] = (float)cs; tab_1d[4096 * 64 + i] = (float)sn; }
    }
    PH_END;

    for (int layer = 0; layer < DEPTH; ++layer) {
        const int j = layer >> 1; const bool even = (layer & 1) == 0;
#define W_IN ((bf16*)(WB + WB_IN))
#define W_QB ((bf16*)(WB + WB_QB))
#define W_KVB ((bf16*)(WB + WB_KVB))
#define W_OUT ((bf16*)(WB + WB_OUT))
#define W_XQ ((bf16*)(WB + WB_XQ))
#define W_XKV ((bf16*)(WB + WB_XKV))
#define W_XO ((bf16*)(WB + WB_XO))
#define W_UP ((bf16*)(WB + WB_UP))
#define W_DOWN ((bf16*)(WB + WB_DOWN))

        if (PH_ON && PEN(1)) { PH_LANE;
            if (even) {
                convert_matrix(INP(I_W_IN_AB) + (size_t)j * DM * AB_IN, DM, AB_IN, W_IN, scr, gw, NGW, lane);
                for (size_t i = (size_t)gw * 64 + lane; i < (size_t)(AB_PAD - AB_IN) * DM / 8; i += (size_t)NGW * 64) { u32x4 z = (u32x4){0u, 0u, 0u, 0u}; asm volatile("" : "+v"(z)); ((u32x4*)(W_IN + (size_t)AB_IN * DM))[i] = z; }
                convert_matrix(INP(I_W_QB) + (size_t)j * 512 * 1536, 512, 1536, W_QB, scr, gw, NGW, lane);
                convert_matrix(INP(I_W_KVB) + (size_t)j * 512 * 2048, 512, 2048, W_KVB, scr, gw, NGW, lane);
                convert_matrix(INP(I_W_OUT_AB) + (size_t)j * DM * DM, DM, DM, W_OUT, scr, gw, NGW, lane);
            } else {
                convert_matrix(INP(I_W_IN_CD) + (size_t)j * DM * CD_IN, DM, CD_IN, W_IN, scr, gw, NGW, lane);
                convert_matrix(INP(I_W_OUT_CD) + (size_t)j * DM * DM, DM, DM, W_OUT, scr, gw, NGW, lane);
            }
            convert_matrix(INP(I_W_XQ) + (size_t)layer * DM * 512, DM, 512, W_XQ, scr, gw, NGW, lane);
            convert_matrix(INP(I_W_XKV) + (size_t)layer * DM * 1024, DM, 1024, W_XKV, scr, gw, NGW, lane);
            convert_matrix(INP(I_W_XO) + (size_t)layer * 512 * DM, 512, DM, W_XO, scr, gw, NGW, lane);
            convert_matrix(INP(I_W_UP) + (size_t)layer * DM * DFF, DM, DFF, W_UP, scr, gw, NGW, lane);
            convert_matrix(INP(I_W_DOWN) + (size_t)layer * DFF * DM, DFF, DM, W_DOWN, scr, gw, NGW, lane);
            const float* g = INP(I_NORM_MIX) + layer * DM;
            for (int m = gw; m < T; m += NGW) {
                if (layer == 0) { const float* src = (m < T_PROMPT) ? INP(I_XP) + (size_t)m * DM : INP(I_XS) + (size_t)(m - T_PROMPT) * DM;
                    norm_row_2048(src, g, H + (size_t)m * DM, X + (size_t)m * DM, lane); }
                else norm_row_2048(X + (size_t)m * DM, g, H + (size_t)m * DM, nullptr, lane);
            }
        }
        PH_END;

        if (even) {
            bf16* PROJ = (bf16*)(BIG + BIG_PROJ); bf16* Q = (bf16*)(BIG + BIG_Q); bf16* KV = (bf16*)(BIG + BIG_KV);
            if (PH_ON && PEN(2)) { PH_LANE;
                pg8::Gemm g{H, W_IN, T, AB_PAD, DM, DM, DM}; pg8::StaticOrder S; S.init(T, AB_PAD, G, bx);
                pg8::EpiBf16<0> E{PROJ, AB_PAD, 0, 0};
                pg8::gemm_phase(lds, g, S, E, wave);
            }
            PH_END;
            if (PH_ON && PEN(3)) { PH_LANE;
                const float* qn = INP(I_MLA_QN) + j * 512; const float* kvn = INP(I_MLA_KVN) + j * 512; const float* gqn = INP(I_GQA_QN) + j * 128; const float* gkn = INP(I_GQA_KN) + j * 128;
                for (int m = gw; m < T; m += NGW) even_row_fix(PROJ + (size_t)m * AB_PAD, m & (SEQ - 1), qn, kvn, gqn, gkn, tab_mla, lane);
            }
            PH_END;
            if (PH_ON && PEN(4)) { PH_LANE;
#pragma unroll 1
                for (int gi = 0; gi < 2; ++gi) {
                    pg8::Gemm g{PROJ + (gi ? 512 : 0), gi ? W_KVB : W_QB, T, gi ? 2048 : 1536, 512, AB_PAD, 512}; pg8::StaticOrder S; S.init(T, g.N, G, bx);
                    pg8::EpiBf16<0> E{gi ? KV : Q, g.N, 0, 0};
                    pg8::gemm_phase(lds, g, S, E, wave);
                }
            }
            PH_END;
            if (PH_ON && PEN(5)) { PH_LANE; for (int m = gw; m < T; m += NGW) mla_q_rope_row(Q + (size_t)m * 1536, m & (SEQ - 1), tab_mla, lane); }
            PH_END;
            if (PH_ON) {
                if (PEN(6))
                for (int u = vcu; u < NSEQ * 8 * 16; u += G) { const int qb = u & 15, h = (u >> 4) & 7, b = u >> 7; const size_t t0 = (size_t)b * SEQ;
                    att::dense_unit<192, 1>(Q + (t0 + qb * 256) * 1536 + h * 192, 1536, KV + t0 * 2048 + h * 256, 2048, PROJ + t0 * AB_PAD + 1024, AB_PAD,
                                         KV + t0 * 2048 + h * 256 + 128, 2048, H + (t0 + qb * 256) * DM + h * 128, DM, SEQ, (LAS char*)lds, wave); }
                if (PEN(21))
                for (int u = vcu; u < NSEQ * 8 * 16; u += G) { const int qb = u & 15, h = (u >> 4) & 7, b = u >> 7; const size_t t0 = (size_t)b * SEQ; const int kvh = h >> 2;
                    att::dense_unit<128, 2>(PROJ + (t0 + qb * 256) * AB_PAD + 1088 + h * 128, AB_PAD, PROJ + t0 * AB_PAD + 2112 + kvh * 128, AB_PAD, nullptr, 0,
                                         PROJ + t0 * AB_PAD + 2368 + kvh * 128, AB_PAD, H + (t0 + qb * 256) * DM + 1024 + h * 128, DM, SEQ, (LAS char*)lds, wave); }
            }
            PH_END;
        } else {
            bf16* NQ = (bf16*)(BIG + 0 * BIG_SPLIT); bf16* NK = (bf16*)(BIG + 1 * BIG_SPLIT); bf16* NV = (bf16*)(BIG + 2 * BIG_SPLIT);
            bf16* DQ = (bf16*)(BIG + 3 * BIG_SPLIT); bf16* DK = (bf16*)(BIG + 4 * BIG_SPLIT); bf16* DV = (bf16*)(BIG + 5 * BIG_SPLIT); bf16* OC = NQ;
            if (PH_ON && PEN(7)) { PH_LANE;
                pg8::Gemm g{H, W_IN, T, CD_IN, DM, DM, DM}; pg8::StaticOrder S; S.init(T, CD_IN, G, bx);
                pg8::EpiBf16<0> E{NQ, 1024, 1024, BIG_SPLIT / 2};
                pg8::gemm_phase(lds, g, S, E, wave);
            }
            PH_END;
            if (PH_ON && PEN(8)) { PH_LANE; for (int m = gw; m < T; m += NGW) { rope1d_row(DQ + (size_t)m * 1024, m & (SEQ - 1), tab_1d, lane); rope1d_row(DK + (size_t)m * 1024, m & (SEQ - 1), tab_1d, lane); } }
            PH_END;
            if (PH_ON && PEN(9)) { PH_LANE;
                const float* rpb = INP(I_RPB) + (size_t)j * 8 * 465;
                for (int u = vcu; u < NSEQ * 8 * 16; u += G) { const int qb = u & 15, h = (u >> 4) & 7, b = u >> 7; const size_t t0 = (size_t)b * SEQ;
                    att::na_unit(NQ + (t0 + qb * 256) * 1024 + h * 128, 1024, NK + t0 * 1024 + h * 128, NV + t0 * 1024 + h * 128, 1024,
                                 H + (t0 + qb * 256) * DM + h * 128, DM, qb * 4, rpb + h * 465, (LAS char*)lds, wave); }
            }
            PH_END;
            if (PH_ON && PEN(10)) { PH_LANE;
                for (int u = vcu; u < NSEQ * 16 * 16; u += G) { const int qb = u & 15, hh = (u >> 4) & 15, b = u >> 8; const size_t t0 = (size_t)b * SEQ;
                    const int vh = hh & 1, c = (hh >> 1) & 1, h = hh >> 2;
                    att::dense_unit<128, 2>(DQ + (t0 + qb * 256) * 1024 + (2 * h + c) * 128, 1024, DK + t0 * 1024 + (2 * h + c) * 128, 1024, nullptr, 0,
                                         DV + t0 * 1024 + h * 256 + vh * 128, 1024, OC + (t0 + qb * 256) * 2048 + h * 512 + c * 256 + vh * 128, 2048, SEQ, (LAS char*)lds, wave); }
            }
            PH_END;
            if (PH_ON && PEN(11)) { PH_LANE;
                const float* lp = INP(I_DLAM) + j * 512;
                const float a0 = lp[lane] * lp[128 + lane] + lp[64 + lane] * lp[128 + 64 + lane], a1 = lp[256 + lane] * lp[384 + lane] + lp[256 + 64 + lane] * lp[384 + 64 + lane];
                const float lam_init = (layer == 1) ? 0.35550906759096934f : 0.5560582041556406f;
                const float lam = expf(wave_sum(a0)) - expf(wave_sum(a1)) + lam_init;
                const float* subln = INP(I_SUBLN) + j * 256;
                for (int m = gw; m < T; m += NGW) diff_combine_row(OC + (size_t)m * 2048, H + (size_t)m * DM + 1024, lam, 1.f - lam_init, subln, lane);
            }
            PH_END;
        }
        if (PH_ON && PEN(12)) { PH_LANE;
            pg8::Gemm g{H, W_OUT, T, DM, DM, DM, DM}; pg8::StaticOrder S; S.init(T, DM, G, bx);
            pg8::EpiResid E{X, DM};
            pg8::gemm_phase(lds, g, S, E, wave);
        }
        PH_END;
        if (PH_ON && PEN(13)) { PH_LANE;
            const float* g = INP(I_NORM_XA) + layer * DM; const float* gm = INP(I_NORM_MEM) + layer * DM;
            for (int m = gw; m < T + TM; m += NGW) {
                if (m < T) norm_row_2048(X + (size_t)m * DM, g, H + (size_t)m * DM, nullptr, lane);
                else { const int r = m - T; const float* src = (r < 8 * MEMLEN) ? INP(I_MP) + (size_t)r * DM : INP(I_MS) + (size_t)(r - 8 * MEMLEN) * DM;
                    norm_row_2048(src, gm, MN + (size_t)r * DM, nullptr, lane); }
            }
        }
        PH_END;
        {
            bf16* XQ = (bf16*)(BIG + BIG_XQ); bf16* XO = (bf16*)(BIG + BIG_XO);
            if (PH_ON && PEN(14)) { PH_LANE;
#pragma unroll 1
                for (int gi = 0; gi < 2; ++gi) {
                    pg8::Gemm g{gi ? MN : H, gi ? W_XKV : W_XQ, gi ? TM : T, gi ? 1024 : 512, DM, DM, DM}; pg8::StaticOrder S; S.init(g.M, g.N, G, bx);
                    pg8::EpiBf16<0> E{gi ? MKV : XQ, g.N, 0, 0};
                    pg8::gemm_phase(lds, g, S, E, wave);
                }
            }
            PH_END;
            if (PH_ON && PEN(15)) { PH_LANE;
                for (int u = vcu; u < NSEQ * 4 * 16; u += G) { const int qb = u & 15, h = (u >> 4) & 3, b = u >> 6; const size_t t0 = (size_t)b * SEQ;
                    att::dense_unit<128, 2>(XQ + (t0 + qb * 256) * 512 + h * 128, 512, MKV + (size_t)b * MEMLEN * 1024 + h * 128, 1024, nullptr, 0,
                                         MKV + (size_t)b * MEMLEN * 1024 + 512 + h * 128, 1024, XO + (t0 + qb * 256) * 512 + h * 128, 512, MEMLEN, (LAS char*)lds, wave); }
            }
            PH_END;
            if (PH_ON && PEN(16)) { PH_LANE;
                pg8::Gemm g{XO, W_XO, T, DM, 512, 512, 512}; pg8::StaticOrder S; S.init(T, DM, G, bx);
                pg8::EpiResid E{X, DM};
                pg8::gemm_phase(lds, g, S, E, wave);
            }
            PH_END;
        }
        if (PH_ON && PEN(17)) { PH_LANE; const float* g = INP(I_NORM_MLP) + layer * DM; for (int m = gw; m < T; m += NGW) norm_row_2048(X + (size_t)m * DM, g, H + (size_t)m * DM, nullptr, lane); }
        PH_END;
        {
            bf16* U = (bf16*)(BIG + BIG_U);
#pragma unroll 1
            for (int ch = 0; ch < N_MLP_CHUNKS; ++ch) {
                if (PH_ON && PEN(18)) { PH_LANE;
                    pg8::Gemm g{H + (size_t)ch * MLP_CHUNK * DM, W_UP, MLP_CHUNK, DFF, DM, DM, DM}; pg8::StaticOrder S; S.init(MLP_CHUNK, DFF, G, bx);
                    pg8::EpiBf16<2> E{U, DFF, 0, 0};
                    pg8::gemm_phase(lds, g, S, E, wave);
                }
                PH_END;
                if (PH_ON && PEN(19)) { PH_LANE;
                    pg8::Gemm g{U, W_DOWN, MLP_CHUNK, DM, DFF, DFF, DFF}; pg8::StaticOrder S; S.init(MLP_CHUNK, DM, G, bx);
                    pg8::EpiResid E{X + (size_t)ch * MLP_CHUNK * DM, DM};
                    pg8::gemm_phase(lds, g, S, E, wave);
                }
                PH_END;
            }
        }
    }
    if (PH_ON && PEN(20)) { PH_LANE; const float* g = INP(I_FINAL); for (int m = gw; m < T; m += NGW) final_norm_row(X + (size_t)m * DM, g, lane); }
#undef PH_ON
#undef PH_END
}

extern "C" void kernel_launch(void* const* d_in, const int* in_sizes, int n_in, void* d_out, int out_size, void* d_ws, size_t ws_size, hipStream_t stream) {
    static int grid = 0;
    if (grid == 0) {
        if (n_in != 27 || out_size != T * DM || ws_size < WS_END) { fprintf(stderr, "kernel_launch: shape mismatch: n_in %d out %d ws %zu (need %zu)\n", n_in, out_size, ws_size, (size_t)WS_END); grid = -1; return; }
        int dev = 0, cus = 0, per_cu = 0;
        if (hipGetDevice(&dev) != hipSuccess || hipDeviceGetAttribute(&cus, hipDeviceAttributeMultiprocessorCount, dev) != hipSuccess) { grid = -1; return; }
        if (hipFuncSetAttribute((const void*)fwd, hipFuncAttributeMaxDynamicSharedMemorySize, LDS_BYTES) != hipSuccess) { fprintf(stderr, "kernel_launch: hipFuncSetAttribute failed\n"); grid = -1; return; }
        if (hipOccupancyMaxActiveBlocksPerMultiprocessor(&per_cu, (const void*)fwd, 512, LDS_BYTES) != hipSuccess || per_cu < 1) { fprintf(stderr, "kernel_launch: occupancy query says %d\n", per_cu); }
        (void)hipGetLastError();
        grid = cus;
    }
    if (grid < 0) return;
    if (hipMemsetAsync((char*)d_ws + WS_CTL, 0, CTL_ZERO_BYTES, stream) != hipSuccess) return;
    Args a{};
    for (int i = 0; i < 27; ++i) a.in[i] = (const float*)d_in[i];
    a.out = (float*)d_out; a.ws = (unsigned char*)d_ws; a.ph_lo = 0; a.ph_hi = 1 << 30;
    hipLaunchKernelGGL(fwd, dim3(grid), dim3(512), LDS_BYTES, stream, a);
    const hipError_t le = hipPeekAtLastError();
    if (le != hipSuccess) fprintf(stderr, "kernel_launch: launch failed: %s\n", hipGetErrorName(le));
}
```

Measured before the change: 27.14 ms.

## Fold RMSNorm passes into GEMM epilogues via per-row partial sums and gain-scaled weights

Residual GEMM epilogues now also write a bf16 copy of the residual stream and per-tile partial sums of squares. The following projection GEMMs read the bf16 copy and apply the RMS scale in their epilogue, with norm gains folded into the transposed weights. This removes the standalone norm phases before cross-attention, before the MLP and at the final norm. Query rope and qk-norm also move inside the attention kernel's Q load, dropping separate row passes. In exchange it adds extra workspace traffic for the partial sums and a wider fp32 residual read/write pattern, and it changes rounding because normalization now happens after the bf16 matmul.

```diff
diff --git a/kernel.hip b/kernel.hip
--- a/kernel.hip
+++ b/kernel.hip
@@ -55,45 +55,63 @@
     }
 };
 
-template <int ACT  > struct EpiBf16 {
+template <int W> __device__ __forceinline__ float row_ss(const float* ps, int row, int fq) {
+    float s;
+    if constexpr (W == 32) { const f32x4 a = *(const f32x4*)(ps + (size_t)row * 32 + fq * 8), b = *(const f32x4*)(ps + (size_t)row * 32 + fq * 8 + 4); s = ((a.x + a.y) + (a.z + a.w)) + ((b.x + b.y) + (b.z + b.w)); }
+    else { const f32x2 a = *(const f32x2*)(ps + (size_t)row * 8 + fq * 2); s = a.x + a.y; }
+    s += swz_xor<16>(s); s += other_half(s, fq < 2); return s;
+}
+template <int ACT  , int RSW> struct EpiBf16 {
     static constexpr bool PERM = true;
-    bf16* O; int ldc; int split_cols; size_t split_stride;
+    bf16* O; int ldc; int split_cols; size_t split_stride; const float* rs_in; float rs_inv_dim; float* ss_out; size_t ss_stride;
     __device__ __forceinline__ void operator()(const f32x4 (&acc)[2][2][4][2], const Unit& u, int wr, int wc, int fr, int fq) const {
         const int row0 = u.pm * BM + wr * 64 + fr; int colt = u.pn * BM; bf16* base = O;
         if (split_cols) { const int t = colt / split_cols; base += (size_t)t * split_stride; colt -= t * split_cols; }
         const int col0 = colt + wc * 32 + 8 * fq;
+        const bool do_ss = (ss_out != nullptr) && (u.pn < 4);
+        float* ssp = do_ss ? ss_out + (size_t)(u.pn >> 1) * ss_stride + (u.pn & 1) * 4 + wc : nullptr;
 #pragma unroll
         for (int ai = 0; ai < 2; ++ai)
 #pragma unroll
-            for (int m = 0; m < 4; ++m) { bf16* rowp = base + (size_t)(row0 + ai * HALF + m * 16) * ldc + col0;
-#pragma unroll
-                for (int bj = 0; bj < 2; ++bj) { f32x4 v0 = acc[ai][bj][m][0], v1 = acc[ai][bj][m][1];
+            for (int m = 0; m < 4; ++m) { const int row = row0 + ai * HALF + m * 16; bf16* rowp = base + (size_t)row * ldc + col0;
+                float rs = 1.f; if (rs_in) rs = 1.f / sqrtf(row_ss<RSW>(rs_in, row, fq) * rs_inv_dim + EPS);
+                float ss = 0.f;
+#pragma unroll
+                for (int bj = 0; bj < 2; ++bj) { f32x4 v0 = acc[ai][bj][m][0] * rs, v1 = acc[ai][bj][m][1] * rs;
                     if (ACT == 2) {
 #pragma unroll
                         for (int j = 0; j < 4; ++j) { const float a = fmaxf(v0[j], 0.f), b = fmaxf(v1[j], 0.f); v0[j] = a * a; v1[j] = b * b; } }
                     u32x4 w; w.x = cvt_pk_bf16(v0[0], v0[1]); w.y = cvt_pk_bf16(v0[2], v0[3]); w.z = cvt_pk_bf16(v1[0], v1[1]); w.w = cvt_pk_bf16(v1[2], v1[3]);
-                    *(u32x4*)(rowp + bj * HALF) = w; } }
+                    *(u32x4*)(rowp + bj * HALF) = w;
+                    if (do_ss) { const float a0 = bflo(w.x), a1 = bfhi(w.x), a2 = bflo(w.y), a3 = bfhi(w.y), a4 = bflo(w.z), a5 = bfhi(w.z), a6 = bflo(w.w), a7 = bfhi(w.w);
+                        ss += (a0 * a0 + a1 * a1) + (a2 * a2 + a3 * a3) + (a4 * a4 + a5 * a5) + (a6 * a6 + a7 * a7); } }
+                if (do_ss) { ss += swz_xor<16>(ss); ss += other_half(ss, fq < 2); if (fq == 0) ssp[(size_t)row * 8] = ss; } }
     }
 };
-struct EpiResid {
-    static constexpr bool PERM = false;
-    float* C; int ldc;
+struct EpiResidX {
+    static constexpr bool PERM = true;
+    float* C; bf16* XB; float* ps; int ldc;
     __device__ __forceinline__ void operator()(const f32x4 (&acc)[2][2][4][2], const Unit& u, int wr, int wc, int fr, int fq) const {
-        const int row0 = u.pm * BM + wr * 64 + fr, col0 = u.pn * BM + wc * 32 + 4 * fq;
-#pragma unroll
-        for (int ai = 0; ai < 2; ++ai)
-#pragma unroll
-            for (int m = 0; m < 4; ++m) { float* rowp = C + (size_t)(row0 + ai * HALF + m * 16) * ldc + col0;
-                f32x4 c[2][2];
-#pragma unroll
-                for (int bj = 0; bj < 2; ++bj)
-#pragma unroll
-                    for (int n = 0; n < 2; ++n) c[bj][n] = *(const f32x4*)(rowp + bj * HALF + n * 16);
-#pragma unroll
-                for (int bj = 0; bj < 2; ++bj)
-#pragma unroll
-                    for (int n = 0; n < 2; ++n) *(f32x4*)(rowp + bj * HALF + n * 16) = c[bj][n] + acc[ai][bj][m][n];
-                asm volatile("" ::: "memory"); }
+        const int row0 = u.pm * BM + wr * 64 + fr, col0 = u.pn * BM + wc * 32 + 8 * fq;
+        float* psp = ps + u.pn * 4 + wc;
+#pragma unroll
+        for (int ai = 0; ai < 2; ++ai) {
+            f32x4 c[4][2][2];
+#pragma unroll
+            for (int m = 0; m < 4; ++m) { const float* rowp = C + (size_t)(row0 + ai * HALF + m * 16) * ldc + col0;
+#pragma unroll
+                for (int bj = 0; bj < 2; ++bj) { c[m][bj][0] = *(const f32x4*)(rowp + bj * HALF); c[m][bj][1] = *(const f32x4*)(rowp + bj * HALF + 4); } }
+#pragma unroll
+            for (int m = 0; m < 4; ++m) { const int row = row0 + ai * HALF + m * 16; float* rowp = C + (size_t)row * ldc + col0; bf16* xbp = XB + (size_t)row * ldc + col0;
+                float ss = 0.f;
+#pragma unroll
+                for (int bj = 0; bj < 2; ++bj) { const f32x4 v0 = c[m][bj][0] + acc[ai][bj][m][0], v1 = c[m][bj][1] + acc[ai][bj][m][1];
+                    *(f32x4*)(rowp + bj * HALF) = v0; *(f32x4*)(rowp + bj * HALF + 4) = v1;
+                    u32x4 w; w.x = cvt_pk_bf16(v0[0], v0[1]); w.y = cvt_pk_bf16(v0[2], v0[3]); w.z = cvt_pk_bf16(v1[0], v1[1]); w.w = cvt_pk_bf16(v1[2], v1[3]);
+                    *(u32x4*)(xbp + bj * HALF) = w;
+                    ss += (v0[0] * v0[0] + v0[1] * v0[1]) + (v0[2] * v0[2] + v0[3] * v0[3]) + (v1[0] * v1[0] + v1[1] * v1[1]) + (v1[2] * v1[2] + v1[3] * v1[3]); }
+                ss += swz_xor<16>(ss); ss += other_half(ss, fq < 2); if (fq == 0) psp[(size_t)row * 32] = ss; }
+            asm volatile("" ::: "memory"); }
     }
 };
 
@@ -287,9 +305,31 @@
         *(u32x4*)(Ob + (unsigned)(wid * 32 + row) * (unsigned)ldo + c16 * 8) = w; }
 }
 
-template <int DQK, int SDEPTH>
+__device__ __forceinline__ void unpack8(bf16x8 v, float (&x)[8]) {
+#pragma unroll
+    for (int e = 0; e < 8; ++e) x[e] = bf2f((unsigned short)v[e]);
+}
+__device__ __forceinline__ bf16x8 pack8(const float (&x)[8]) {
+    u32x4 w; w.x = cvt_pk_bf16(x[0], x[1]); w.y = cvt_pk_bf16(x[2], x[3]); w.z = cvt_pk_bf16(x[4], x[5]); w.w = cvt_pk_bf16(x[6], x[7]); return __builtin_bit_cast(bf16x8, w);
+}
+__device__ __forceinline__ void rope_pair(bf16x8& f1, bf16x8& f2, const float* ct, const float* st, float mul, const float* g1, const float* g2) {
+    float x1[8], x2[8], a[8], b[8]; unpack8(f1, x1); unpack8(f2, x2);
+    const f32x4 c0 = *(const f32x4*)ct, c1 = *(const f32x4*)(ct + 4), s0 = *(const f32x4*)st, s1 = *(const f32x4*)(st + 4);
+    const float c[8] = {c0.x, c0.y, c0.z, c0.w, c1.x, c1.y, c1.z, c1.w}, s[8] = {s0.x, s0.y, s0.z, s0.w, s1.x, s1.y, s1.z, s1.w};
+    if (g1) {
+        const f32x4 ga = *(const f32x4*)g1, gb = *(const f32x4*)(g1 + 4), gc = *(const f32x4*)g2, gd = *(const f32x4*)(g2 + 4);
+        const float gg1[8] = {ga.x, ga.y, ga.z, ga.w, gb.x, gb.y, gb.z, gb.w}, gg2[8] = {gc.x, gc.y, gc.z, gc.w, gd.x, gd.y, gd.z, gd.w};
+#pragma unroll
+        for (int e = 0; e < 8; ++e) { x1[e] = x1[e] * mul * gg1[e]; x2[e] = x2[e] * mul * gg2[e]; }
+    }
+#pragma unroll
+    for (int e = 0; e < 8; ++e) { a[e] = x1[e] * c[e] - x2[e] * s[e]; b[e] = x2[e] * c[e] + x1[e] * s[e]; }
+    f1 = pack8(a); f2 = pack8(b);
+}
+template <int DQK, int SDEPTH, int QMODE>
 __device__ __forceinline__ void dense_unit(const bf16* __restrict__ Qb, int ldq, const bf16* __restrict__ Kh, int ldk, const bf16* __restrict__ K2h, int ldk2,
-                                           const bf16* __restrict__ Vh, int ldv, bf16* __restrict__ Ob, int ldo, int seq, LAS char* lds, int wid) {
+                                           const bf16* __restrict__ Vh, int ldv, bf16* __restrict__ Ob, int ldo, int seq, LAS char* lds, int wid,
+                                           int qpos0, const float* __restrict__ tab, const float* __restrict__ qgain) {
     using CF = Cfg<DQK>; constexpr int KP = CF::KP, SHM_K = CF::SHM_K, ND0 = DQK / 16;
     const int lane = lane_id_fresh(), tid = wid * 64 + lane, r32 = lane & 31, hi = lane >> 5;
     LAS char* V_lds = lds; LAS char* K_lds = lds + CF::OFF_K;
@@ -297,11 +337,36 @@
     float m_reg = -1e30f, l_reg = 0; f32x16 o[4] = {}; bf16x8 qr[CF::NREG];
     const LAS char* Qs = lds + CF::OFF_QS + wid * (1024 * CF::NPARK) + lane * 16;
     { const unsigned qo = (unsigned)(wid * 32 + r32) * (unsigned)ldq + hi * 8;
-#pragma unroll
-      for (int d0 = 0; d0 < CF::NREG; ++d0) qr[d0] = *(const bf16x8*)(Qb + qo + d0 * 16);
+      bf16x8 qraw[ND0];
+#pragma unroll
+      for (int d0 = 0; d0 < ND0; ++d0) qraw[d0] = *(const bf16x8*)(Qb + qo + d0 * 16);
+      const int pos = qpos0 + wid * 32 + r32;
+      if constexpr (QMODE == 1) {
+          const float* ct = tab + pos * 32 + hi * 8; const float* st = ct + 4096 * 32;
+          rope_pair(qraw[8], qraw[10], ct, st, 1.f, nullptr, nullptr); rope_pair(qraw[9], qraw[11], ct + 16, st + 16, 1.f, nullptr, nullptr);
+      } else if constexpr (QMODE == 2) {
+          const float* ct = tab + pos * 64 + hi * 8; const float* st = ct + 4096 * 64;
+#pragma unroll
+          for (int g = 0; g < 4; ++g) rope_pair(qraw[g], qraw[g + 4], ct + g * 16, st + g * 16, 1.f, nullptr, nullptr);
+      } else if constexpr (QMODE == 3) {
+          float ss = 0.f;
+#pragma unroll
+          for (int d0 = 0; d0 < 8; ++d0) { float x[8]; unpack8(qraw[d0], x);
+#pragma unroll
+              for (int e = 0; e < 8; ++e) ss += x[e] * x[e]; }
+          ss += other_half(ss, hi == 0);
+          const float rstd = 1.f / sqrtf(ss * (1.f / 128.f) + EPS);
+          const float* ctr = tab + (pos >> 6) * 32 + hi * 8; const float* str = ctr + 4096 * 32; const float* ctc = tab + (pos & 63) * 32 + hi * 8; const float* stc = ctc + 4096 * 32;
+          const float* gq = qgain + hi * 8;
+#pragma unroll
+          for (int g = 0; g < 2; ++g) { rope_pair(qraw[g], qraw[g + 2], ctr + g * 16, str + g * 16, rstd, gq + g * 16, gq + (g + 2) * 16);
+                                        rope_pair(qraw[4 + g], qraw[6 + g], ctc + g * 16, stc + g * 16, rstd, gq + (4 + g) * 16, gq + (6 + g) * 16); }
+      }
+#pragma unroll
+      for (int d0 = 0; d0 < CF::NREG; ++d0) qr[d0] = qraw[d0];
       if constexpr (CF::NPARK > 0) {
 #pragma unroll
-          for (int d0 = CF::NREG; d0 < ND0; ++d0) { const bf16x8 t = *(const bf16x8*)(Qb + qo + d0 * 16); *(LAS bf16x8*)((LAS char*)Qs + (d0 - CF::NREG) * 1024) = t; } } }
+          for (int d0 = CF::NREG; d0 < ND0; ++d0) *(LAS bf16x8*)((LAS char*)Qs + (d0 - CF::NREG) * 1024) = qraw[d0]; } }
     const int sr = tid >> 4, sc = (tid & 15) * 8, vst0 = v_st(sr, sc), vst1 = v_st(32 + sr, sc);
     const int kst0 = KSWZ(KP, sr, sc * 2), kst1 = KSWZ(KP, 32 + sr, sc * 2);
     const int kr2 = tid >> 3, c2 = (tid & 7) * 8, kst2 = KSWZ(KP, kr2, (128 + c2) * 2);
@@ -401,8 +466,8 @@
 
 constexpr size_t MiB = 1u << 20;
 constexpr size_t WS_CTL = 0, CTL_ZERO_BYTES = 1 * MiB;
-constexpr size_t WS_TAB_MLA = 1 * MiB;
-constexpr size_t WS_TAB_1D = 2 * MiB;
+constexpr size_t WS_TAB_MLA = 5 * MiB;
+constexpr size_t WS_TAB_1D = 6 * MiB;
 constexpr size_t WS_MN = 8 * MiB;
 constexpr size_t WS_MKV = 20 * MiB;
 constexpr size_t WS_WB = 32 * MiB;
@@ -413,7 +478,10 @@
 constexpr size_t BIG_SPLIT = 96 * MiB;
 constexpr size_t BIG_XQ = 0, BIG_XO = 48 * MiB;
 constexpr size_t BIG_U = 0;
-constexpr size_t WS_END = WS_BIG + 600 * MiB;
+constexpr size_t BIG_XBA = 400 * MiB;
+constexpr size_t WS_PS = WS_BIG + 600 * MiB;
+constexpr size_t PS_BYTES = (size_t)T * 32 * 4, PSC_BYTES = (size_t)T * 8 * 4;
+constexpr size_t WS_END = WS_PS + 3 * PS_BYTES + 2 * PSC_BYTES;
 constexpr int CW_BAR = 4096;
 
 constexpr int RING_BYTES = 135168, MISC_OFF = RING_BYTES + 320, PTR_OFF = RING_BYTES + 1024, LDS_BYTES = 147456;
@@ -482,10 +550,10 @@
 }
 
 #define LDS_WAIT() asm volatile("s_waitcnt lgkmcnt(0)" ::: "memory")
-__device__ __forceinline__ void transpose_item(const float* W, int K, int N, bf16* WT, LAS float* scr, int item, int lane) {
+__device__ __forceinline__ void transpose_item(const float* W, int K, int N, bf16* WT, const float* gain, LAS float* scr, int item, int lane) {
     const int nblk = N / 32, kb = item / nblk, nb = item % nblk, k0 = 64 * kb, n0 = 32 * nb;
 #pragma unroll 8
-    for (int i = 0; i < 32; ++i) { const int kk = 2 * i + (lane >> 5); scr[kk * 33 + (lane & 31)] = W[(size_t)(k0 + kk) * N + n0 + (lane & 31)]; }
+    for (int i = 0; i < 32; ++i) { const int kk = 2 * i + (lane >> 5); const float gk = gain ? gain[k0 + kk] : 1.f; scr[kk * 33 + (lane & 31)] = W[(size_t)(k0 + kk) * N + n0 + (lane & 31)] * gk; }
     LDS_WAIT(); asm volatile("" ::: "memory");
     const int c = lane & 7;
 #pragma unroll
@@ -494,9 +562,22 @@
         *(u32x4*)(WT + (size_t)(n0 + n) * K + k0 + 8 * c) = o; }
     LDS_WAIT(); asm volatile("" ::: "memory");
 }
-__device__ __forceinline__ void convert_matrix(const float* W, int K, int N, bf16* WT, LAS float* scr, int gw, int NGW, int lane) {
+__device__ __forceinline__ void convert_matrix(const float* W, int K, int N, bf16* WT, const float* gain, LAS float* scr, int gw, int NGW, int lane) {
     const int nitems = (K / 64) * (N / 32);
-    for (int it = gw; it < nitems; it += NGW) transpose_item(W, K, N, WT, scr, it, lane);
+    for (int it = gw; it < nitems; it += NGW) transpose_item(W, K, N, WT, gain, scr, it, lane);
+}
+__device__ __forceinline__ void init_row_2048(const float* xrow, float* copy, bf16* xb, float* ssp, int lane) {
+    const f32x4* xr = (const f32x4*)xrow + lane;
+    f32x4 v[8]; float s = 0.f;
+#pragma unroll
+    for (int j = 0; j < 8; ++j) { v[j] = xr[64 * j]; s += (v[j].x * v[j].x + v[j].y * v[j].y) + (v[j].z * v[j].z + v[j].w * v[j].w); }
+    s = wave_sum(s);
+#pragma unroll
+    for (int j = 0; j < 8; ++j) ((f32x4*)copy + lane)[64 * j] = v[j];
+    u32x2* o8 = (u32x2*)xb + lane;
+#pragma unroll
+    for (int j = 0; j < 8; ++j) { u32x2 w; w.x = cvt_pk_bf16(v[j].x, v[j].y); w.y = cvt_pk_bf16(v[j].z, v[j].w); o8[64 * j] = w; }
+    if (lane < 32) ssp[lane] = (lane == 0) ? s : 0.f;
 }
 __device__ __forceinline__ void norm_row_2048(const float* xrow, const float* g, bf16* orow, float* copy, int lane) {
     const f32x4* xr = (const f32x4*)xrow + lane;
@@ -511,12 +592,12 @@
 #pragma unroll
     for (int j = 0; j < 8; ++j) { const f32x4 gg = ((const f32x4*)g + lane)[64 * j]; u32x2 w; w.x = cvt_pk_bf16(v[j].x * rstd * gg.x, v[j].y * rstd * gg.y); w.y = cvt_pk_bf16(v[j].z * rstd * gg.z, v[j].w * rstd * gg.w); o8[64 * j] = w; }
 }
-__device__ __forceinline__ void final_norm_row(float* xrow, const float* g, int lane) {
+__device__ __forceinline__ void final_norm_row(float* xrow, const float* g, float ss, int lane) {
     f32x4* xr = (f32x4*)xrow + lane;
-    f32x4 v[8]; float s = 0.f;
-#pragma unroll
-    for (int j = 0; j < 8; ++j) { v[j] = xr[64 * j]; s += (v[j].x * v[j].x + v[j].y * v[j].y) + (v[j].z * v[j].z + v[j].w * v[j].w); }
-    const float rstd = 1.f / sqrtf(wave_sum(s) * (1.f / 2048.f) + EPS);
+    f32x4 v[8];
+#pragma unroll
+    for (int j = 0; j < 8; ++j) v[j] = xr[64 * j];
+    const float rstd = 1.f / sqrtf(ss * (1.f / 2048.f) + EPS);
 #pragma unroll
     for (int j = 0; j < 8; ++j) { const f32x4 gg = ((const f32x4*)g + lane)[64 * j]; xr[64 * j] = v[j] * rstd * gg; }
 }
@@ -555,6 +636,28 @@
         *p = cvt_pk_bf16(r0, r1);
     }
 }
+__device__ __forceinline__ void even_row_fix_k(bf16* row, int pos, const float* gkn, const float* tab_mla, int lane) {
+    const float* cosm = tab_mla; const float* sinm = tab_mla + 4096 * 32;
+    { bf16* p = row + 1024 + lane; const float x = bf2f(*p); const float y = other_half(x, lane < 32); const int f = lane & 31;
+      const float c = cosm[pos * 32 + f], s = sinm[pos * 32 + f];
+      const float r = (lane < 32) ? (x * c - y * s) : (x * c + y * s);
+      *p = (bf16)(cvt_pk_bf16(r, 0.f) & 0xffffu); }
+    const int prow = pos >> 6, pcol = pos & 63;
+    const int e0 = 2 * lane, f0 = e0 & 31; const int tp = (e0 < 64) ? prow : pcol;
+    const float c0 = cosm[tp * 32 + f0], s0 = sinm[tp * 32 + f0], c1 = cosm[tp * 32 + f0 + 1], s1 = sinm[tp * 32 + f0 + 1];
+    const bool first = ((e0 & 32) == 0);
+#pragma unroll
+    for (int h = 0; h < 2; ++h) {
+        unsigned* p = (unsigned*)(row + 2112 + h * 128) + lane; const unsigned w = *p; const float* g = gkn + e0;
+        float x0 = bflo(w), x1 = bfhi(w);
+        const float rstd = 1.f / sqrtf(wave_sum(x0 * x0 + x1 * x1) * (1.f / 128.f) + EPS);
+        x0 = x0 * rstd * g[0]; x1 = x1 * rstd * g[1];
+        const float y0 = swz_xor<16>(x0), y1 = swz_xor<16>(x1);
+        const float r0 = first ? (x0 * c0 - y0 * s0) : (x0 * c0 + y0 * s0);
+        const float r1 = first ? (x1 * c1 - y1 * s1) : (x1 * c1 + y1 * s1);
+        *p = cvt_pk_bf16(r0, r1);
+    }
+}
 __device__ __forceinline__ void mla_q_rope_row(bf16* row, int pos, const float* tab_mla, int lane) {
     const int h = lane >> 3, s4 = (lane & 7) * 4;
     u32x2* p1 = (u32x2*)(row + h * 192 + 128 + s4); u32x2* p2 = (u32x2*)(row + h * 192 + 160 + s4);
@@ -642,6 +745,10 @@
 #define PH_MASK 0xffffffffu
 #endif
 #define PEN(k) (((PH_MASK) >> (k)) & 1u)
+#ifndef PROBE_REP
+#define PROBE_REP 0u
+#endif
+#define REPS(k) (1 + (int)(((PROBE_REP) >> (k)) & 1u))
 #define PH_ON (ph >= lo && ph < hi)
 #define PH_LANE const int lane = lane_id_fresh(), tid = wave * 64 + lane; (void)tid; (void)lane
 #define PH_END do { if (ph >= lo && ph + 1 < hi) xcd_barrier(bar, wave); ++ph; } while (0)
@@ -654,14 +761,21 @@
 #define tab_1d ((float*)(WSP + WS_TAB_1D))
 #define MN ((bf16*)(WSP + WS_MN))
 #define MKV ((bf16*)(WSP + WS_MKV))
+#define PSQ(i) ((float*)(WSP + WS_PS + (size_t)(i) * PS_BYTES))
+#define PSC(i) ((float*)(WSP + WS_PS + 3 * PS_BYTES + (size_t)(i) * PSC_BYTES))
+#define XBH H
+#define XBA ((bf16*)(BIG + BIG_XBA))
     LAS float* scr = (LAS float*)(lds + wave * 16384);
 
-    if (PH_ON && PEN(0)) { PH_LANE;
+    if (PH_ON && PEN(0)) for (int rep_ = 0; rep_ < REPS(0); ++rep_) { PH_LANE;
         const int gt = vcu * 512 + tid, NT_ = G * 512;
         for (int i = gt; i < 4096 * 32; i += NT_) { const int pos = i >> 5, f = i & 31; double inv = 1.0; for (int k = 0; k < f; ++k) inv *= 0.7498942093324558273;
             const float ang = (float)pos * (float)inv; double sn, cs; sincos_d((double)ang, sn, cs); tab_mla[i] = (float)cs; tab_mla[4096 * 32 + i] = (float)sn; }
         for (int i = gt; i < 4096 * 64; i += NT_) { const int pos = i >> 6, f = i & 63; double inv = 1.0; for (int k = 0; k < f; ++k) inv *= 0.8659643233600653524;
             const float ang = (float)pos * (float)inv; double sn, cs; sincos_d((double)ang, sn, cs); tab_1d[i] = (float)cs; tab_1d[4096 * 64 + i] = (float)sn; }
+        float* ss0 = PSQ(0);
+        for (int m = gw; m < T; m += NGW) { const float* src = (m < T_PROMPT) ? INP(I_XP) + (size_t)m * DM : INP(I_XS) + (size_t)(m - T_PROMPT) * DM;
+            init_row_2048(src, X + (size_t)m * DM, XBH + (size_t)m * DM, ss0 + (size_t)m * 32, lane); }
     }
     PH_END;
 
@@ -677,92 +791,86 @@
 #define W_UP ((bf16*)(WB + WB_UP))
 #define W_DOWN ((bf16*)(WB + WB_DOWN))
 
-        if (PH_ON && PEN(1)) { PH_LANE;
+        if (PH_ON && PEN(1)) for (int rep_ = 0; rep_ < REPS(1); ++rep_) { PH_LANE;
+            const float* gmix = INP(I_NORM_MIX) + layer * DM;
             if (even) {
-                convert_matrix(INP(I_W_IN_AB) + (size_t)j * DM * AB_IN, DM, AB_IN, W_IN, scr, gw, NGW, lane);
+                convert_matrix(INP(I_W_IN_AB) + (size_t)j * DM * AB_IN, DM, AB_IN, W_IN, gmix, scr, gw, NGW, lane);
                 for (size_t i = (size_t)gw * 64 + lane; i < (size_t)(AB_PAD - AB_IN) * DM / 8; i += (size_t)NGW * 64) { u32x4 z = (u32x4){0u, 0u, 0u, 0u}; asm volatile("" : "+v"(z)); ((u32x4*)(W_IN + (size_t)AB_IN * DM))[i] = z; }
-                convert_matrix(INP(I_W_QB) + (size_t)j * 512 * 1536, 512, 1536, W_QB, scr, gw, NGW, lane);
-                convert_matrix(INP(I_W_KVB) + (size_t)j * 512 * 2048, 512, 2048, W_KVB, scr, gw, NGW, lane);
-                convert_matrix(INP(I_W_OUT_AB) + (size_t)j * DM * DM, DM, DM, W_OUT, scr, gw, NGW, lane);
+                convert_matrix(INP(I_W_QB) + (size_t)j * 512 * 1536, 512, 1536, W_QB, INP(I_MLA_QN) + j * 512, scr, gw, NGW, lane);
+                convert_matrix(INP(I_W_KVB) + (size_t)j * 512 * 2048, 512, 2048, W_KVB, INP(I_MLA_KVN) + j * 512, scr, gw, NGW, lane);
+                convert_matrix(INP(I_W_OUT_AB) + (size_t)j * DM * DM, DM, DM, W_OUT, nullptr, scr, gw, NGW, lane);
             } else {
-                convert_matrix(INP(I_W_IN_CD) + (size_t)j * DM * CD_IN, DM, CD_IN, W_IN, scr, gw, NGW, lane);
-                convert_matrix(INP(I_W_OUT_CD) + (size_t)j * DM * DM, DM, DM, W_OUT, scr, gw, NGW, lane);
-            }
-            convert_matrix(INP(I_W_XQ) + (size_t)layer * DM * 512, DM, 512, W_XQ, scr, gw, NGW, lane);
-            convert_matrix(INP(I_W_XKV) + (size_t)layer * DM * 1024, DM, 1024, W_XKV, scr, gw, NGW, lane);
-            convert_matrix(INP(I_W_XO) + (size_t)layer * 512 * DM, 512, DM, W_XO, scr, gw, NGW, lane);
-            convert_matrix(INP(I_W_UP) + (size_t)layer * DM * DFF, DM, DFF, W_UP, scr, gw, NGW, lane);
-            convert_matrix(INP(I_W_DOWN) + (size_t)layer * DFF * DM, DFF, DM, W_DOWN, scr, gw, NGW, lane);
-            const float* g = INP(I_NORM_MIX) + layer * DM;
-            for (int m = gw; m < T; m += NGW) {
-                if (layer == 0) { const float* src = (m < T_PROMPT) ? INP(I_XP) + (size_t)m * DM : INP(I_XS) + (size_t)(m - T_PROMPT) * DM;
-                    norm_row_2048(src, g, H + (size_t)m * DM, X + (size_t)m * DM, lane); }
-                else norm_row_2048(X + (size_t)m * DM, g, H + (size_t)m * DM, nullptr, lane);
-            }
+                convert_matrix(INP(I_W_IN_CD) + (size_t)j * DM * CD_IN, DM, CD_IN, W_IN, gmix, scr, gw, NGW, lane);
+                convert_matrix(INP(I_W_OUT_CD) + (size_t)j * DM * DM, DM, DM, W_OUT, nullptr, scr, gw, NGW, lane);
+            }
+            convert_matrix(INP(I_W_XQ) + (size_t)layer * DM * 512, DM, 512, W_XQ, INP(I_NORM_XA) + layer * DM, scr, gw, NGW, lane);
+            convert_matrix(INP(I_W_XKV) + (size_t)layer * DM * 1024, DM, 1024, W_XKV, nullptr, scr, gw, NGW, lane);
+            convert_matrix(INP(I_W_XO) + (size_t)layer * 512 * DM, 512, DM, W_XO, nullptr, scr, gw, NGW, lane);
+            convert_matrix(INP(I_W_UP) + (size_t)layer * DM * DFF, DM, DFF, W_UP, INP(I_NORM_MLP) + layer * DM, scr, gw, NGW, lane);
+            convert_matrix(INP(I_W_DOWN) + (size_t)layer * DFF * DM, DFF, DM, W_DOWN, nullptr, scr, gw, NGW, lane);
+            const float* gm = INP(I_NORM_MEM) + layer * DM;
+            for (int r = gw; r < TM; r += NGW) { const float* src = (r < 8 * MEMLEN) ? INP(I_MP) + (size_t)r * DM : INP(I_MS) + (size_t)(r - 8 * MEMLEN) * DM;
+                norm_row_2048(src, gm, MN + (size_t)r * DM, nullptr, lane); }
         }
         PH_END;
 
         if (even) {
             bf16* PROJ = (bf16*)(BIG + BIG_PROJ); bf16* Q = (bf16*)(BIG + BIG_Q); bf16* KV = (bf16*)(BIG + BIG_KV);
-            if (PH_ON && PEN(2)) { PH_LANE;
-                pg8::Gemm g{H, W_IN, T, AB_PAD, DM, DM, DM}; pg8::StaticOrder S; S.init(T, AB_PAD, G, bx);
-                pg8::EpiBf16<0> E{PROJ, AB_PAD, 0, 0};
+            if (PH_ON && PEN(2)) for (int rep_ = 0; rep_ < REPS(2); ++rep_) { PH_LANE;
+                pg8::Gemm g{XBH, W_IN, T, AB_PAD, DM, DM, DM}; pg8::StaticOrder S; S.init(T, AB_PAD, G, bx);
+                pg8::EpiBf16<0, 32> E{PROJ, AB_PAD, 0, 0, PSQ(0), 1.f / 2048.f, PSC(0), PSC_BYTES / 4};
                 pg8::gemm_phase(lds, g, S, E, wave);
             }
             PH_END;
-            if (PH_ON && PEN(3)) { PH_LANE;
-                const float* qn = INP(I_MLA_QN) + j * 512; const float* kvn = INP(I_MLA_KVN) + j * 512; const float* gqn = INP(I_GQA_QN) + j * 128; const float* gkn = INP(I_GQA_KN) + j * 128;
-                for (int m = gw; m < T; m += NGW) even_row_fix(PROJ + (size_t)m * AB_PAD, m & (SEQ - 1), qn, kvn, gqn, gkn, tab_mla, lane);
-            }
-            PH_END;
-            if (PH_ON && PEN(4)) { PH_LANE;
+            if (PH_ON && PEN(3)) for (int rep_ = 0; rep_ < REPS(3); ++rep_) { PH_LANE;
+                const float* gkn = INP(I_GQA_KN) + j * 128;
+                for (int m = gw; m < T; m += NGW) even_row_fix_k(PROJ + (size_t)m * AB_PAD, m & (SEQ - 1), gkn, tab_mla, lane);
+            }
+            if (PH_ON && PEN(4)) for (int rep_ = 0; rep_ < REPS(4); ++rep_) { PH_LANE;
 #pragma unroll 1
                 for (int gi = 0; gi < 2; ++gi) {
                     pg8::Gemm g{PROJ + (gi ? 512 : 0), gi ? W_KVB : W_QB, T, gi ? 2048 : 1536, 512, AB_PAD, 512}; pg8::StaticOrder S; S.init(T, g.N, G, bx);
-                    pg8::EpiBf16<0> E{gi ? KV : Q, g.N, 0, 0};
+                    pg8::EpiBf16<0, 8> E{gi ? KV : Q, g.N, 0, 0, PSC(gi), 1.f / 512.f, nullptr, 0};
                     pg8::gemm_phase(lds, g, S, E, wave);
                 }
             }
             PH_END;
-            if (PH_ON && PEN(5)) { PH_LANE; for (int m = gw; m < T; m += NGW) mla_q_rope_row(Q + (size_t)m * 1536, m & (SEQ - 1), tab_mla, lane); }
-            PH_END;
             if (PH_ON) {
-                if (PEN(6))
+                for (int rep_ = 0; rep_ < REPS(6); ++rep_)
                 for (int u = vcu; u < NSEQ * 8 * 16; u += G) { const int qb = u & 15, h = (u >> 4) & 7, b = u >> 7; const size_t t0 = (size_t)b * SEQ;
-                    att::dense_unit<192, 1>(Q + (t0 + qb * 256) * 1536 + h * 192, 1536, KV + t0 * 2048 + h * 256, 2048, PROJ + t0 * AB_PAD + 1024, AB_PAD,
-                                         KV + t0 * 2048 + h * 256 + 128, 2048, H + (t0 + qb * 256) * DM + h * 128, DM, SEQ, (LAS char*)lds, wave); }
-                if (PEN(21))
+                    att::dense_unit<192, 1, 1>(Q + (t0 + qb * 256) * 1536 + h * 192, 1536, KV + t0 * 2048 + h * 256, 2048, PROJ + t0 * AB_PAD + 1024, AB_PAD,
+                                         KV + t0 * 2048 + h * 256 + 128, 2048, H + (t0 + qb * 256) * DM + h * 128, DM, SEQ, (LAS char*)lds, wave, qb * 256, tab_mla, nullptr); }
+                for (int rep_ = 0; rep_ < REPS(21); ++rep_)
                 for (int u = vcu; u < NSEQ * 8 * 16; u += G) { const int qb = u & 15, h = (u >> 4) & 7, b = u >> 7; const size_t t0 = (size_t)b * SEQ; const int kvh = h >> 2;
-                    att::dense_unit<128, 2>(PROJ + (t0 + qb * 256) * AB_PAD + 1088 + h * 128, AB_PAD, PROJ + t0 * AB_PAD + 2112 + kvh * 128, AB_PAD, nullptr, 0,
-                                         PROJ + t0 * AB_PAD + 2368 + kvh * 128, AB_PAD, H + (t0 + qb * 256) * DM + 1024 + h * 128, DM, SEQ, (LAS char*)lds, wave); }
+                    att::dense_unit<128, 2, 3>(PROJ + (t0 + qb * 256) * AB_PAD + 1088 + h * 128, AB_PAD, PROJ + t0 * AB_PAD + 2112 + kvh * 128, AB_PAD, nullptr, 0,
+                                         PROJ + t0 * AB_PAD + 2368 + kvh * 128, AB_PAD, H + (t0 + qb * 256) * DM + 1024 + h * 128, DM, SEQ, (LAS char*)lds, wave, qb * 256, tab_mla, INP(I_GQA_QN) + j * 128); }
             }
             PH_END;
         } else {
             bf16* NQ = (bf16*)(BIG + 0 * BIG_SPLIT); bf16* NK = (bf16*)(BIG + 1 * BIG_SPLIT); bf16* NV = (bf16*)(BIG + 2 * BIG_SPLIT);
             bf16* DQ = (bf16*)(BIG + 3 * BIG_SPLIT); bf16* DK = (bf16*)(BIG + 4 * BIG_SPLIT); bf16* DV = (bf16*)(BIG + 5 * BIG_SPLIT); bf16* OC = NQ;
-            if (PH_ON && PEN(7)) { PH_LANE;
-                pg8::Gemm g{H, W_IN, T, CD_IN, DM, DM, DM}; pg8::StaticOrder S; S.init(T, CD_IN, G, bx);
-                pg8::EpiBf16<0> E{NQ, 1024, 1024, BIG_SPLIT / 2};
+            if (PH_ON && PEN(7)) for (int rep_ = 0; rep_ < REPS(7); ++rep_) { PH_LANE;
+                pg8::Gemm g{XBH, W_IN, T, CD_IN, DM, DM, DM}; pg8::StaticOrder S; S.init(T, CD_IN, G, bx);
+                pg8::EpiBf16<0, 32> E{NQ, 1024, 1024, BIG_SPLIT / 2, PSQ(0), 1.f / 2048.f, nullptr, 0};
                 pg8::gemm_phase(lds, g, S, E, wave);
             }
             PH_END;
-            if (PH_ON && PEN(8)) { PH_LANE; for (int m = gw; m < T; m += NGW) { rope1d_row(DQ + (size_t)m * 1024, m & (SEQ - 1), tab_1d, lane); rope1d_row(DK + (size_t)m * 1024, m & (SEQ - 1), tab_1d, lane); } }
-            PH_END;
-            if (PH_ON && PEN(9)) { PH_LANE;
+            if (PH_ON && PEN(8)) for (int rep_ = 0; rep_ < REPS(8); ++rep_) { PH_LANE; for (int m = gw; m < T; m += NGW) rope1d_row(DK + (size_t)m * 1024, m & (SEQ - 1), tab_1d, lane); }
+            if (PH_ON && PEN(9)) for (int rep_ = 0; rep_ < REPS(9); ++rep_) { PH_LANE;
                 const float* rpb = INP(I_RPB) + (size_t)j * 8 * 465;
                 for (int u = vcu; u < NSEQ * 8 * 16; u += G) { const int qb = u & 15, h = (u >> 4) & 7, b = u >> 7; const size_t t0 = (size_t)b * SEQ;
                     att::na_unit(NQ + (t0 + qb * 256) * 1024 + h * 128, 1024, NK + t0 * 1024 + h * 128, NV + t0 * 1024 + h * 128, 1024,
                                  H + (t0 + qb * 256) * DM + h * 128, DM, qb * 4, rpb + h * 465, (LAS char*)lds, wave); }
             }
             PH_END;
-            if (PH_ON && PEN(10)) { PH_LANE;
+            if (PH_ON && PEN(10)) for (int rep_ = 0; rep_ < REPS(10); ++rep_) { PH_LANE;
                 for (int u = vcu; u < NSEQ * 16 * 16; u += G) { const int qb = u & 15, hh = (u >> 4) & 15, b = u >> 8; const size_t t0 = (size_t)b * SEQ;
                     const int vh = hh & 1, c = (hh >> 1) & 1, h = hh >> 2;
-                    att::dense_unit<128, 2>(DQ + (t0 + qb * 256) * 1024 + (2 * h + c) * 128, 1024, DK + t0 * 1024 + (2 * h + c) * 128, 1024, nullptr, 0,
-                                         DV + t0 * 1024 + h * 256 + vh * 128, 1024, OC + (t0 + qb * 256) * 2048 + h * 512 + c * 256 + vh * 128, 2048, SEQ, (LAS char*)lds, wave); }
+                    att::dense_unit<128, 2, 2>(DQ + (t0 + qb * 256) * 1024 + (2 * h + c) * 128, 1024, DK + t0 * 1024 + (2 * h + c) * 128, 1024, nullptr, 0,
+                                         DV + t0 * 1024 + h * 256 + vh * 128, 1024, OC + (t0 + qb * 256) * 2048 + h * 512 + c * 256 + vh * 128, 2048, SEQ, (LAS char*)lds, wave, qb * 256, tab_1d, nullptr); }
             }
             PH_END;
-            if (PH_ON && PEN(11)) { PH_LANE;
+            if (PH_ON && PEN(11)) for (int rep_ = 0; rep_ < REPS(11); ++rep_) { PH_LANE;
                 const float* lp = INP(I_DLAM) + j * 512;
                 const float a0 = lp[lane] * lp[128 + lane] + lp[64 + lane] * lp[128 + 64 + lane], a1 = lp[256 + lane] * lp[384 + lane] + lp[256 + 64 + lane] * lp[384 + 64 + lane];
                 const float lam_init = (layer == 1) ? 0.35550906759096934f : 0.5560582041556406f;
@@ -772,67 +880,57 @@
             }
             PH_END;
         }
-        if (PH_ON && PEN(12)) { PH_LANE;
+        if (PH_ON && PEN(12)) for (int rep_ = 0; rep_ < REPS(12); ++rep_) { PH_LANE;
             pg8::Gemm g{H, W_OUT, T, DM, DM, DM, DM}; pg8::StaticOrder S; S.init(T, DM, G, bx);
-            pg8::EpiResid E{X, DM};
+            pg8::EpiResidX E{X, XBA, PSQ(1), DM};
             pg8::gemm_phase(lds, g, S, E, wave);
-        }
-        PH_END;
-        if (PH_ON && PEN(13)) { PH_LANE;
-            const float* g = INP(I_NORM_XA) + layer * DM; const float* gm = INP(I_NORM_MEM) + layer * DM;
-            for (int m = gw; m < T + TM; m += NGW) {
-                if (m < T) norm_row_2048(X + (size_t)m * DM, g, H + (size_t)m * DM, nullptr, lane);
-                else { const int r = m - T; const float* src = (r < 8 * MEMLEN) ? INP(I_MP) + (size_t)r * DM : INP(I_MS) + (size_t)(r - 8 * MEMLEN) * DM;
-                    norm_row_2048(src, gm, MN + (size_t)r * DM, nullptr, lane); }
-            }
         }
         PH_END;
         {
             bf16* XQ = (bf16*)(BIG + BIG_XQ); bf16* XO = (bf16*)(BIG + BIG_XO);
-            if (PH_ON && PEN(14)) { PH_LANE;
+            if (PH_ON && PEN(14)) for (int rep_ = 0; rep_ < REPS(14); ++rep_) { PH_LANE;
 #pragma unroll 1
                 for (int gi = 0; gi < 2; ++gi) {
-                    pg8::Gemm g{gi ? MN : H, gi ? W_XKV : W_XQ, gi ? TM : T, gi ? 1024 : 512, DM, DM, DM}; pg8::StaticOrder S; S.init(g.M, g.N, G, bx);
-                    pg8::EpiBf16<0> E{gi ? MKV : XQ, g.N, 0, 0};
+                    pg8::Gemm g{gi ? MN : XBA, gi ? W_XKV : W_XQ, gi ? TM : T, gi ? 1024 : 512, DM, DM, DM}; pg8::StaticOrder S; S.init(g.M, g.N, G, bx);
+                    pg8::EpiBf16<0, 32> E{gi ? MKV : XQ, g.N, 0, 0, gi ? nullptr : PSQ(1), 1.f / 2048.f, nullptr, 0};
                     pg8::gemm_phase(lds, g, S, E, wave);
                 }
             }
             PH_END;
-            if (PH_ON && PEN(15)) { PH_LANE;
+            if (PH_ON && PEN(15)) for (int rep_ = 0; rep_ < REPS(15); ++rep_) { PH_LANE;
                 for (int u = vcu; u < NSEQ * 4 * 16; u += G) { const int qb = u & 15, h = (u >> 4) & 3, b = u >> 6; const size_t t0 = (size_t)b * SEQ;
-                    att::dense_unit<128, 2>(XQ + (t0 + qb * 256) * 512 + h * 128, 512, MKV + (size_t)b * MEMLEN * 1024 + h * 128, 1024, nullptr, 0,
-                                         MKV + (size_t)b * MEMLEN * 1024 + 512 + h * 128, 1024, XO + (t0 + qb * 256) * 512 + h * 128, 512, MEMLEN, (LAS char*)lds, wave); }
+                    att::dense_unit<128, 2, 0>(XQ + (t0 + qb * 256) * 512 + h * 128, 512, MKV + (size_t)b * MEMLEN * 1024 + h * 128, 1024, nullptr, 0,
+                                         MKV + (size_t)b * MEMLEN * 1024 + 512 + h * 128, 1024, XO + (t0 + qb * 256) * 512 + h * 128, 512, MEMLEN, (LAS char*)lds, wave, 0, nullptr, nullptr); }
             }
             PH_END;
-            if (PH_ON && PEN(16)) { PH_LANE;
+            if (PH_ON && PEN(16)) for (int rep_ = 0; rep_ < REPS(16); ++rep_) { PH_LANE;
                 pg8::Gemm g{XO, W_XO, T, DM, 512, 512, 512}; pg8::StaticOrder S; S.init(T, DM, G, bx);
-                pg8::EpiResid E{X, DM};
+                pg8::EpiResidX E{X, XBA, PSQ(2), DM};
                 pg8::gemm_phase(lds, g, S, E, wave);
             }
             PH_END;
         }
-        if (PH_ON && PEN(17)) { PH_LANE; const float* g = INP(I_NORM_MLP) + layer * DM; for (int m = gw; m < T; m += NGW) norm_row_2048(X + (size_t)m * DM, g, H + (size_t)m * DM, nullptr, lane); }
-        PH_END;
         {
             bf16* U = (bf16*)(BIG + BIG_U);
 #pragma unroll 1
             for (int ch = 0; ch < N_MLP_CHUNKS; ++ch) {
-                if (PH_ON && PEN(18)) { PH_LANE;
-                    pg8::Gemm g{H + (size_t)ch * MLP_CHUNK * DM, W_UP, MLP_CHUNK, DFF, DM, DM, DM}; pg8::StaticOrder S; S.init(MLP_CHUNK, DFF, G, bx);
-                    pg8::EpiBf16<2> E{U, DFF, 0, 0};
+                if (PH_ON && PEN(18)) for (int rep_ = 0; rep_ < REPS(18); ++rep_) { PH_LANE;
+                    pg8::Gemm g{XBA + (size_t)ch * MLP_CHUNK * DM, W_UP, MLP_CHUNK, DFF, DM, DM, DM}; pg8::StaticOrder S; S.init(MLP_CHUNK, DFF, G, bx);
+                    pg8::EpiBf16<2, 32> E{U, DFF, 0, 0, PSQ(2) + (size_t)ch * MLP_CHUNK * 32, 1.f / 2048.f, nullptr, 0};
                     pg8::gemm_phase(lds, g, S, E, wave);
                 }
                 PH_END;
-                if (PH_ON && PEN(19)) { PH_LANE;
+                if (PH_ON && PEN(19)) for (int rep_ = 0; rep_ < REPS(19); ++rep_) { PH_LANE;
                     pg8::Gemm g{U, W_DOWN, MLP_CHUNK, DM, DFF, DFF, DFF}; pg8::StaticOrder S; S.init(MLP_CHUNK, DM, G, bx);
-                    pg8::EpiResid E{X + (size_t)ch * MLP_CHUNK * DM, DM};
+                    pg8::EpiResidX E{X + (size_t)ch * MLP_CHUNK * DM, XBH + (size_t)ch * MLP_CHUNK * DM, PSQ(0) + (size_t)ch * MLP_CHUNK * 32, DM};
                     pg8::gemm_phase(lds, g, S, E, wave);
                 }
                 PH_END;
             }
         }
     }
-    if (PH_ON && PEN(20)) { PH_LANE; const float* g = INP(I_FINAL); for (int m = gw; m < T; m += NGW) final_norm_row(X + (size_t)m * DM, g, lane); }
+    if (PH_ON && PEN(20)) for (int rep_ = 0; rep_ < REPS(20); ++rep_) { PH_LANE; const float* g = INP(I_FINAL); const float* ssf = PSQ(0);
+        for (int m = gw; m < T; m += NGW) final_norm_row(X + (size_t)m * DM, g, wave_sum(lane < 32 ? ssf[(size_t)m * 32 + lane] : 0.f), lane); }
 #undef PH_ON
 #undef PH_END
 }
```

Measured after the change: 26.98 ms. No clear change (-0.6%).
